# Optimization experiments

Hardware: AMD Instinct MI355X
Metric: run time of the kernel (lower is better)

Reference implementation:

```python
"""One inference step of a 4-layer hybrid streaming encoder trunk (chunk-causal, CHUNK=64).

Layer i: x += Mixer_{i mod 2}(RMSNorm(x)); x += CrossAttn(RMSNorm(x), memory); x += SwiGLU(RMSNorm(x)).
Mixer 0 = forgetting attention (FoX, per-frame causal, cumulative log-forget bias, output gate).
Mixer 1 = multi-head latent attention (DeepSeek-V3 style, compressed KV latent + decoupled rotary key),
          block-causal chunk mask.
Final RMSNorm on the output.

Inputs:
  x_prompt (BATCH, SEQ, D)             first SEQ frames of BATCH new streams (positions 0..SEQ-1)
  x_sample (DEC_BATCH, DEC_SEQ, D)     next frames of running streams (positions PAST_LEN..)
  mem_prompt (BATCH, N_MEM, D)         memory tokens of the prompt group
  cache_fox_k / cache_fox_v (N_FOX, DEC_BATCH, PAST_LEN, FOX_HEADS, FOX_HEAD_DIM)
  cache_fox_logf (N_FOX, DEC_BATCH, PAST_LEN, FOX_HEADS)   log forget value per cached row/head
  cache_mla_ckv (N_MLA, DEC_BATCH, PAST_LEN, MLA_KV_LORA)  normalised compressed latent
  cache_mla_krope (N_MLA, DEC_BATCH, PAST_LEN, MLA_ROPE)   rotated decoupled key
  cache_mem_k / cache_mem_v (DEPTH, DEC_BATCH, N_MEM, X_HEADS, X_HEAD_DIM)
  followed by the shared weights.

Returns the tuple:
  (y_prompt (BATCH, SEQ, D), y_sample (DEC_BATCH, DEC_SEQ, D),
   fox_k_p, fox_v_p (N_FOX, BATCH, SEQ, FOX_HEADS, FOX_HEAD_DIM), fox_logf_p (N_FOX, BATCH, SEQ, FOX_HEADS),
   mla_ckv_p (N_MLA, BATCH, SEQ, MLA_KV_LORA), mla_krope_p (N_MLA, BATCH, SEQ, MLA_ROPE),
   mem_k_p, mem_v_p (DEPTH, BATCH, N_MEM, X_HEADS, X_HEAD_DIM),
   fox_k_s, fox_v_s (N_FOX, DEC_BATCH, DEC_SEQ, FOX_HEADS, FOX_HEAD_DIM), fox_logf_s (N_FOX, DEC_BATCH, DEC_SEQ, FOX_HEADS),
   mla_ckv_s (N_MLA, DEC_BATCH, DEC_SEQ, MLA_KV_LORA), mla_krope_s (N_MLA, DEC_BATCH, DEC_SEQ, MLA_ROPE))
"""
import jax, jax.numpy as jnp
from jax import lax

D_MODEL = 1024
BATCH = 8
SEQ = 4096
DEPTH = 4
DEC_BATCH = 32
DEC_SEQ = 16
PAST_LEN = 2048

CHUNK = 64
Q_BLOCK = 128
N_MEM = 256
EPS = 1e-6
FOX_HEADS = 16
FOX_HEAD_DIM = D_MODEL // FOX_HEADS
FOX_WIDTH = FOX_HEADS * FOX_HEAD_DIM
FOX_IN = 3 * FOX_WIDTH + FOX_HEADS + FOX_WIDTH
FOX_SCALE = FOX_HEAD_DIM ** -0.5
MLA_HEADS = 16
MLA_NOPE = 64
MLA_ROPE = 32
MLA_V = 64
MLA_Q_LORA = 384
MLA_KV_LORA = 256
MLA_DOWN = MLA_Q_LORA + MLA_KV_LORA + MLA_ROPE
MLA_SCALE = (MLA_NOPE + MLA_ROPE) ** -0.5
ROPE_THETA = 10000.0
X_HEADS = 4
X_HEAD_DIM = D_MODEL // X_HEADS
X_WIDTH = X_HEADS * X_HEAD_DIM
X_SCALE = X_HEAD_DIM ** -0.5
D_FF = ((8 * D_MODEL + 3 * 256 - 1) // (3 * 256)) * 256
N_FOX = (DEPTH + 1) // 2
N_MLA = DEPTH // 2


def rms_normalize(x):
    x32 = x.astype(jnp.float32)
    return (x32 * lax.rsqrt(jnp.mean(x32 * x32, axis=-1, keepdims=True) + EPS)).astype(x.dtype)


def rmsnorm(x, g):
    return rms_normalize(x) * g


def rope(x, pos):
    half = x.shape[-1] // 2
    inv = ROPE_THETA ** (-jnp.arange(half, dtype=jnp.float32) / half)
    ang = pos.astype(jnp.float32)[:, None] * inv[None, :]
    if x.ndim == 4:
        ang = ang[:, None, :]
    cos, sin = jnp.cos(ang), jnp.sin(ang)
    x1 = x[..., :half].astype(jnp.float32)
    x2 = x[..., half:].astype(jnp.float32)
    return jnp.concatenate([x1 * cos - x2 * sin, x1 * sin + x2 * cos], axis=-1).astype(x.dtype)


def masked_softmax(scores, mask):
    return jax.nn.softmax(jnp.where(mask, scores, -jnp.inf), axis=-1)


def sweep_query_blocks(block_fn, q_arrays, q_pos):
    t = q_pos.shape[0]
    if t <= Q_BLOCK:
        return block_fn(*q_arrays, q_pos)
    nb = t // Q_BLOCK
    blocks = tuple(jnp.moveaxis(a.reshape((a.shape[0], nb, Q_BLOCK) + a.shape[2:]), 1, 0) for a in q_arrays)
    out = lax.map(lambda args: block_fn(*args), blocks + (q_pos.reshape(nb, Q_BLOCK),))
    out = jnp.moveaxis(out, 0, 1)
    return out.reshape((out.shape[0], t) + out.shape[3:])


def fox_mixer(h, q_pos, past, w_in, b_f, w_out):
    b, t, _ = h.shape
    proj = h @ w_in
    q, k, v, f_pre, gate = jnp.split(proj, [FOX_WIDTH, 2 * FOX_WIDTH, 3 * FOX_WIDTH, 3 * FOX_WIDTH + FOX_HEADS], axis=-1)
    q = q.reshape(b, t, FOX_HEADS, FOX_HEAD_DIM)
    k = k.reshape(b, t, FOX_HEADS, FOX_HEAD_DIM)
    v = v.reshape(b, t, FOX_HEADS, FOX_HEAD_DIM)
    logf = jax.nn.log_sigmoid((f_pre + b_f).astype(jnp.float32))
    if past is None:
        k_all, v_all, lf_all, k_pos = k, v, logf, q_pos
    else:
        k_all = jnp.concatenate([past[0], k], axis=1)
        v_all = jnp.concatenate([past[1], v], axis=1)
        lf_all = jnp.concatenate([past[2].astype(jnp.float32), logf], axis=1)
        k_pos = jnp.arange(k_all.shape[1], dtype=jnp.int32)
    cum = jnp.cumsum(lf_all, axis=1)
    ck = jnp.moveaxis(cum, 1, 2)[:, :, None, :]
    cq_all = cum[:, -t:]

    def block(qb, cqb, pq):
        s = jnp.einsum('bqhd,bkhd->bhqk', qb, k_all).astype(jnp.float32) * FOX_SCALE
        s = s + jnp.moveaxis(cqb, 1, 2)[..., None] - ck
        mask = k_pos[None, :] <= pq[:, None]
        p = masked_softmax(s, mask).astype(v_all.dtype)
        return jnp.einsum('bhqk,bkhd->bqhd', p, v_all)

    o = sweep_query_blocks(block, (q, cq_all), q_pos)
    o = o.reshape(b, t, FOX_WIDTH) * jax.nn.sigmoid(gate)
    return o @ w_out, (k, v, logf.astype(h.dtype))


def mla_mixer(h, q_pos, past, w_a, g_q, g_kv, w_qb, w_kvb, w_out):
    b, t, _ = h.shape
    a = h @ w_a
    c_q, c_kv, k_r = jnp.split(a, [MLA_Q_LORA, MLA_Q_LORA + MLA_KV_LORA], axis=-1)
    q = (rmsnorm(c_q, g_q) @ w_qb).reshape(b, t, MLA_HEADS, MLA_NOPE + MLA_ROPE)
    q_nope, q_rope = jnp.split(q, [MLA_NOPE], axis=-1)
    q_rope = rope(q_rope, q_pos)
    c_kv = rmsnorm(c_kv, g_kv)
    k_r = rope(k_r, q_pos)
    if past is None:
        ckv_all, kr_all, k_pos = c_kv, k_r, q_pos
    else:
        ckv_all = jnp.concatenate([past[0], c_kv], axis=1)
        kr_all = jnp.concatenate([past[1], k_r], axis=1)
        k_pos = jnp.arange(ckv_all.shape[1], dtype=jnp.int32)
    kv = (ckv_all @ w_kvb).reshape(b, ckv_all.shape[1], MLA_HEADS, MLA_NOPE + MLA_V)
    k_nope, v = jnp.split(kv, [MLA_NOPE], axis=-1)
    k_chunk = k_pos // CHUNK

    def block(qn, qr, pq):
        s = (jnp.einsum('bqhn,bkhn->bhqk', qn, k_nope)
             + jnp.einsum('bqhr,bkr->bhqk', qr, kr_all)).astype(jnp.float32) * MLA_SCALE
        mask = k_chunk[None, :] <= (pq // CHUNK)[:, None]
        p = masked_softmax(s, mask).astype(v.dtype)
        return jnp.einsum('bhqk,bkhd->bqhd', p, v)

    o = sweep_query_blocks(block, (q_nope, q_rope), q_pos)
    return o.reshape(b, t, MLA_HEADS * MLA_V) @ w_out, (c_kv, k_r)


def memory_kv(mem, g_mem, w_x_kv):
    m_l = rms_normalize(mem)[None] * g_mem[:, None, None, :]
    kv = jnp.einsum('lbnd,lde->lbne', m_l, w_x_kv)
    k, v = jnp.split(kv, 2, axis=-1)
    shp = (DEPTH, mem.shape[0], mem.shape[1], X_HEADS, X_HEAD_DIM)
    return k.reshape(shp), v.reshape(shp)


def cross_attn(h, mk, mv, w_q, w_o):
    b, t, _ = h.shape
    q = (h @ w_q).reshape(b, t, X_HEADS, X_HEAD_DIM)
    s = jnp.einsum('bqhd,bkhd->bhqk', q, mk).astype(jnp.float32) * X_SCALE
    p = jax.nn.softmax(s, axis=-1).astype(mv.dtype)
    o = jnp.einsum('bhqk,bkhd->bqhd', p, mv).reshape(b, t, X_WIDTH)
    return o @ w_o


def swiglu(h, w_gu, w_down):
    g, u = jnp.split(h @ w_gu, 2, axis=-1)
    return (jax.nn.silu(g) * u) @ w_down


def trunk(x, q_pos, fox_past, mla_past, mem_k, mem_v,
          g_mix, g_cross, g_ffn, g_final,
          w_fox_in, b_fox_f, w_fox_out,
          w_mla_a, g_mla_q, g_mla_kv, w_mla_qb, w_mla_kvb, w_mla_out,
          w_x_q, w_x_o, w_ffn_gu, w_ffn_down):
    fox_k, fox_v, fox_lf, mla_c, mla_r = [], [], [], [], []
    for i in range(DEPTH):
        j = i // 2
        h = rmsnorm(x, g_mix[i])
        if i % 2 == 0:
            past = None if fox_past is None else (fox_past[0][j], fox_past[1][j], fox_past[2][j])
            o, st = fox_mixer(h, q_pos, past, w_fox_in[j], b_fox_f[j], w_fox_out[j])
            fox_k.append(st[0]); fox_v.append(st[1]); fox_lf.append(st[2])
        else:
            past = None if mla_past is None else (mla_past[0][j], mla_past[1][j])
            o, st = mla_mixer(h, q_pos, past, w_mla_a[j], g_mla_q[j], g_mla_kv[j],
                              w_mla_qb[j], w_mla_kvb[j], w_mla_out[j])
            mla_c.append(st[0]); mla_r.append(st[1])
        x = x + o
        x = x + cross_attn(rmsnorm(x, g_cross[i]), mem_k[i], mem_v[i], w_x_q[i], w_x_o[i])
        x = x + swiglu(rmsnorm(x, g_ffn[i]), w_ffn_gu[i], w_ffn_down[i])
    y = rmsnorm(x, g_final)
    return y, jnp.stack(fox_k), jnp.stack(fox_v), jnp.stack(fox_lf), jnp.stack(mla_c), jnp.stack(mla_r)


def setup_inputs(seed: int = 0) -> dict:
    key = jax.random.key(seed)
    ks = iter(jax.random.split(key, 40))
    f32 = jnp.float32

    def nrm(shape, scale=1.0):
        return jax.random.normal(next(ks), shape, f32) * scale

    def gain(shape):
        return 1.0 + 0.05 * nrm(shape)

    d = D_MODEL
    return {
        "x_prompt": nrm((BATCH, SEQ, d)),
        "x_sample": nrm((DEC_BATCH, DEC_SEQ, d)),
        "mem_prompt": nrm((BATCH, N_MEM, d)),
        "cache_fox_k": nrm((N_FOX, DEC_BATCH, PAST_LEN, FOX_HEADS, FOX_HEAD_DIM)),
        "cache_fox_v": nrm((N_FOX, DEC_BATCH, PAST_LEN, FOX_HEADS, FOX_HEAD_DIM)),
        "cache_fox_logf": jax.nn.log_sigmoid(3.0 + 0.5 * nrm((N_FOX, DEC_BATCH, PAST_LEN, FOX_HEADS))),
        "cache_mla_ckv": nrm((N_MLA, DEC_BATCH, PAST_LEN, MLA_KV_LORA)),
        "cache_mla_krope": nrm((N_MLA, DEC_BATCH, PAST_LEN, MLA_ROPE)),
        "cache_mem_k": nrm((DEPTH, DEC_BATCH, N_MEM, X_HEADS, X_HEAD_DIM)),
        "cache_mem_v": nrm((DEPTH, DEC_BATCH, N_MEM, X_HEADS, X_HEAD_DIM)),
        "g_mix": gain((DEPTH, d)),
        "g_cross": gain((DEPTH, d)),
        "g_mem": gain((DEPTH, d)),
        "g_ffn": gain((DEPTH, d)),
        "g_final": gain((d,)),
        "w_fox_in": nrm((N_FOX, d, FOX_IN), d ** -0.5),
        "b_fox_f": 3.0 + 0.5 * nrm((N_FOX, FOX_HEADS)),
        "w_fox_out": nrm((N_FOX, FOX_WIDTH, d), FOX_WIDTH ** -0.5),
        "w_mla_a": nrm((N_MLA, d, MLA_DOWN), d ** -0.5),
        "g_mla_q": gain((N_MLA, MLA_Q_LORA)),
        "g_mla_kv": gain((N_MLA, MLA_KV_LORA)),
        "w_mla_qb": nrm((N_MLA, MLA_Q_LORA, MLA_HEADS * (MLA_NOPE + MLA_ROPE)), MLA_Q_LORA ** -0.5),
        "w_mla_kvb": nrm((N_MLA, MLA_KV_LORA, MLA_HEADS * (MLA_NOPE + MLA_V)), MLA_KV_LORA ** -0.5),
        "w_mla_out": nrm((N_MLA, MLA_HEADS * MLA_V, d), (MLA_HEADS * MLA_V) ** -0.5),
        "w_x_q": nrm((DEPTH, d, X_WIDTH), d ** -0.5),
        "w_x_kv": nrm((DEPTH, d, 2 * X_WIDTH), d ** -0.5),
        "w_x_o": nrm((DEPTH, X_WIDTH, d), X_WIDTH ** -0.5),
        "w_ffn_gu": nrm((DEPTH, d, 2 * D_FF), d ** -0.5),
        "w_ffn_down": nrm((DEPTH, D_FF, d), D_FF ** -0.5),
    }


def reference(x_prompt, x_sample, mem_prompt, cache_fox_k, cache_fox_v, cache_fox_logf,
              cache_mla_ckv, cache_mla_krope, cache_mem_k, cache_mem_v,
              g_mix, g_cross, g_mem, g_ffn, g_final,
              w_fox_in, b_fox_f, w_fox_out,
              w_mla_a, g_mla_q, g_mla_kv, w_mla_qb, w_mla_kvb, w_mla_out,
              w_x_q, w_x_kv, w_x_o, w_ffn_gu, w_ffn_down):
    mem_k_p, mem_v_p = memory_kv(mem_prompt, g_mem, w_x_kv)
    pos_p = jnp.arange(x_prompt.shape[1], dtype=jnp.int32)
    y_prompt, fk_p, fv_p, fl_p, mc_p, mr_p = trunk(
        x_prompt, pos_p, None, None, mem_k_p, mem_v_p,
        g_mix, g_cross, g_ffn, g_final, w_fox_in, b_fox_f, w_fox_out,
        w_mla_a, g_mla_q, g_mla_kv, w_mla_qb, w_mla_kvb, w_mla_out,
        w_x_q, w_x_o, w_ffn_gu, w_ffn_down)
    past_len = cache_fox_k.shape[2]
    pos_s = past_len + jnp.arange(x_sample.shape[1], dtype=jnp.int32)
    y_sample, fk_s, fv_s, fl_s, mc_s, mr_s = trunk(
        x_sample, pos_s, (cache_fox_k, cache_fox_v, cache_fox_logf), (cache_mla_ckv, cache_mla_krope),
        cache_mem_k, cache_mem_v,
        g_mix, g_cross, g_ffn, g_final, w_fox_in, b_fox_f, w_fox_out,
        w_mla_a, g_mla_q, g_mla_kv, w_mla_qb, w_mla_kvb, w_mla_out,
        w_x_q, w_x_o, w_ffn_gu, w_ffn_down)
    return (y_prompt, y_sample,
            fk_p, fv_p, fl_p, mc_p, mr_p, mem_k_p, mem_v_p,
            fk_s, fv_s, fl_s, mc_s, mr_s)
```

## Files before the change

kernel.hip:

```cpp
#include <hip/hip_runtime.h>
#include <cstdint>
#include <cstdio>
#include <cmath>

constexpr int D = 1024, MP = 32768, MS = 512, MT = MP + MS, SEQ = 4096, NBP = 8, NBS = 32, DSEQ = 16, PAST = 2048, NMEM = 256;
constexpr int DFF = 2816, KPAD = 2112;
constexpr float EPS = 1e-6f, LOG2E = 1.4426950408889634f;
constexpr float C2_FOX = 0.125f * LOG2E, C2_MLA = 0.10206207261596575f * LOG2E, C2_X = 0.0625f * LOG2E;

constexpr size_t O_Y = 0;
constexpr size_t O_FKP = (size_t)MT * D;
constexpr size_t O_FVP = O_FKP + (size_t)2 * MP * 1024;
constexpr size_t O_FLP = O_FVP + (size_t)2 * MP * 1024;
constexpr size_t O_MCP = O_FLP + (size_t)2 * MP * 16;
constexpr size_t O_MRP = O_MCP + (size_t)2 * MP * 256;
constexpr size_t O_MKP = O_MRP + (size_t)2 * MP * 32;
constexpr size_t O_MVP = O_MKP + (size_t)4 * 2048 * 1024;
constexpr size_t O_FKS = O_MVP + (size_t)4 * 2048 * 1024;
constexpr size_t O_FVS = O_FKS + (size_t)2 * MS * 1024;
constexpr size_t O_FLS = O_FVS + (size_t)2 * MS * 1024;
constexpr size_t O_MCS = O_FLS + (size_t)2 * MS * 16;
constexpr size_t O_MRS = O_MCS + (size_t)2 * MS * 256;
constexpr size_t O_END = O_MRS + (size_t)2 * MS * 32;

enum { I_XP = 0, I_XS, I_MEM, I_CFK, I_CFV, I_CFL, I_CCKV, I_CKR, I_CMK, I_CMV, I_GMIX, I_GCROSS, I_GMEM, I_GFFN, I_GFINAL,
       I_WFI, I_BFF, I_WFO, I_WMA, I_GMQ, I_GMKV, I_WMQB, I_WMKVB, I_WMO, I_WXQ, I_WXKV, I_WXO, I_WGU, I_WDN, N_IN };


constexpr size_t al256(size_t x) { return (x + 255) & ~(size_t)255; }
constexpr size_t WS_CTL = 0, CTL_ZERO_BYTES = 1u << 20;
constexpr size_t WS_WFI = 2u << 20;
constexpr size_t WS_WFO = WS_WFI + (size_t)2 * 4352 * 1024 * 2;
constexpr size_t WS_WMA = WS_WFO + (size_t)2 * 1024 * 1024 * 2;
constexpr size_t WS_WMQ = WS_WMA + (size_t)2 * 768 * 1024 * 2;
constexpr size_t WS_WMKV = WS_WMQ + (size_t)2 * 1536 * 384 * 2;
constexpr size_t WS_WMKVR = WS_WMKV + (size_t)2 * 2048 * 256 * 2;
constexpr size_t WS_WKN = WS_WMKVR + (size_t)2 * 2048 * 256 * 2;
constexpr size_t WS_WMO = WS_WKN + (size_t)2 * 256 * 2048 * 2;
constexpr size_t WS_WXQ = WS_WMO + (size_t)2 * 1024 * 1024 * 2;
constexpr size_t WS_WXO = WS_WXQ + (size_t)4 * 1024 * 1024 * 2;
constexpr size_t WS_WXKV = WS_WXO + (size_t)4 * 1024 * 1024 * 2;
constexpr size_t WS_WGU = WS_WXKV + (size_t)4 * 2048 * 1024 * 2;
constexpr size_t WS_WDN = WS_WGU + (size_t)4 * 5632 * 1024 * 2;
constexpr size_t WS_WFF = WS_WDN + (size_t)4 * 1024 * 2816 * 2;
constexpr size_t WS_ROPC = WS_WFF + (size_t)2 * 16 * 1024 * 4;
constexpr size_t WS_ROPS = WS_ROPC + (size_t)4096 * 16 * 4;
constexpr size_t WS_XB = WS_ROPS + (size_t)4096 * 16 * 4;
constexpr size_t WS_SSQ = WS_XB + (size_t)MT * 1024 * 2;
constexpr size_t WS_R1 = al256(WS_SSQ + (size_t)MT * 16 * 4);
constexpr size_t SZ_ACT = (size_t)MT * 1024 * 2;
constexpr size_t WS_QF = WS_R1, WS_KF = WS_R1 + SZ_ACT, WS_VF = WS_R1 + 2 * SZ_ACT, WS_GF = WS_R1 + 3 * SZ_ACT;
constexpr size_t WS_QM = WS_R1, WS_KVM = al256(WS_R1 + (size_t)MT * 1536 * 2);
static_assert(WS_KVM + (size_t)MP * 2048 * 2 <= WS_R1 + 4 * SZ_ACT, "MLA overlay fits");
constexpr size_t WS_OM = WS_R1 + 4 * SZ_ACT;
constexpr size_t WS_LFR = WS_OM + SZ_ACT;
constexpr size_t WS_CB = WS_LFR + (size_t)MT * 16 * 4;
constexpr size_t WS_CBS = WS_CB + (size_t)8 * 16 * 4096 * 4;
constexpr size_t WS_CKVU = al256(WS_CBS + (size_t)32 * 16 * 2080 * 4);
constexpr size_t WS_CKVUB = WS_CKVU + (size_t)MT * 256 * 4;
constexpr size_t WS_SSQKV = WS_CKVUB + (size_t)MT * 256 * 2;
constexpr size_t WS_CQ = WS_SSQKV + (size_t)MT * 4 * 4;
constexpr size_t WS_SSQQ = WS_CQ + (size_t)MT * 384 * 2;
constexpr size_t WS_KRB = WS_SSQQ + (size_t)MT * 8 * 4;
constexpr size_t WS_QA = al256(WS_KRB + (size_t)MT * 32 * 2);
constexpr size_t WS_PART = al256(WS_QA + (size_t)288 * 256 * 288 * 2);
constexpr size_t WS_QX = al256(WS_PART + (size_t)32 * 9 * 256 * 264 * 4);
constexpr size_t WS_MB = WS_QX + SZ_ACT;
constexpr size_t WS_MKB = WS_MB + (size_t)2048 * 1024 * 2;
constexpr size_t WS_MVB = WS_MKB + (size_t)4 * 2048 * 1024 * 2;
constexpr size_t WS_HB = WS_MVB + (size_t)4 * 2048 * 1024 * 2;
constexpr size_t WS_END = WS_HB + (size_t)MT * DFF * 2;
constexpr int CW_BAR = 4096;

namespace pg8 {
#define PG8_LAS __attribute__((address_space(3)))
typedef unsigned short bf16_t;
typedef short bf16x8 __attribute__((ext_vector_type(8)));
typedef float f32x4 __attribute__((ext_vector_type(4)));
typedef unsigned u32x4 __attribute__((ext_vector_type(4)));
constexpr int BM = 256, BK = 64, HALF = 128, HTB = HALF * BK * 2  , STAGE_BYTES = 8 * HTB, NXCD = 8, WGM = 8;

__host__ __device__ __forceinline__ int lds_byte(int r, int c) { const int st = (r >> 4) * 2 + (c >> 5), rr = r & 15, cc = c & 31, ob = rr * 64 + cc * 2; return st * 1024 + (ob ^ (((ob >> 9) & 1) << 5)); }
__host__ __device__ __forceinline__ void stage_rc(int b, int& R, int& C) { const int st = b / 1024, sb = b % 1024, swz = sb ^ (((sb >> 9) & 1) << 5); R = (st >> 1) * 16 + swz / 64; C = (st & 1) * 32 + (swz % 64) / 2; }
__host__ __device__ __forceinline__ int perm32(int rho) { const int n = rho >> 4, i = rho & 15; return 8 * (i >> 2) + 4 * n + (i & 3); }

struct Unit { int pm, pn; };
struct Gemm { const bf16_t* A; const bf16_t* Bt; int M, N, K; };

struct StaticOrder {
    int nM, nN, nwg, G, c;
    __host__ __device__ void init(int M, int N, int G_, int c_) { nM = M / BM; nN = N / BM; nwg = nM * nN; G = G_; c = c_; }
    __host__ __device__ bool next(int i, Unit& u) const {
        const long L = (long)i * G + c; if (L >= nwg) return false;
        int wgid = (int)L; { const int q = nwg / NXCD, r = nwg % NXCD, xcd = wgid % NXCD, off = wgid / NXCD; wgid = (xcd < r ? xcd * (q + 1) : r * (q + 1) + (xcd - r) * q) + off; }
        const int nig = WGM * nN, gid = wgid / nig, fm = gid * WGM, gsz = (nM - fm) < WGM ? (nM - fm) : WGM;
        u.pm = fm + ((wgid % nig) % gsz); u.pn = (wgid % nig) / gsz; return true;
    }
    __device__ __forceinline__ void a_ready(const Unit&) const {}
    __device__ __forceinline__ void done(const Unit&) const {}
};

typedef unsigned u32x2 __attribute__((ext_vector_type(2)));
typedef float f32x2v __attribute__((ext_vector_type(2)));
typedef __bf16 bf16x2_t __attribute__((ext_vector_type(2)));
__device__ __forceinline__ unsigned pk_bf16(float lo, float hi) { f32x2v v = {lo, hi}; bf16x2_t b = __builtin_convertvector(v, bf16x2_t); return __builtin_bit_cast(unsigned, b); }
__device__ __forceinline__ u32x2 pk4(f32x4 v) { u32x2 w; w.x = pk_bf16(v[0], v[1]); w.y = pk_bf16(v[2], v[3]); return w; }
__device__ __forceinline__ float dot4(f32x4 v) { return (v[0] * v[0] + v[1] * v[1]) + (v[2] * v[2] + v[3] * v[3]); }
__device__ __forceinline__ float sigm(float z) { return __builtin_amdgcn_rcpf(1.0f + __builtin_amdgcn_exp2f(-z * LOG2E)); }
#define EPI_FENCE() asm volatile("" ::: "memory")
__device__ __forceinline__ int pg8_tid() { int t = threadIdx.x; asm volatile("" : "+v"(t)); return t; }

struct RowScale { const float* p; int stride; int ngrp; float inv_n;
    __device__ __forceinline__ float get(int row, int fq) const {
        float s = 0.f; if (fq < ngrp) { const f32x4 v = *(const f32x4*)(p + (size_t)row * stride + 4 * fq); s = (v[0] + v[1]) + (v[2] + v[3]); }
        s += __shfl_xor(s, 16); s += __shfl_xor(s, 32); return rsqrtf(s * inv_n + EPS); }
    __device__ __forceinline__ void get8(int row0, int fq, float (&r)[2][4]) const {
        float s[2][4];
#pragma unroll
        for (int ai = 0; ai < 2; ++ai)
#pragma unroll
            for (int m = 0; m < 4; ++m) { s[ai][m] = 0.f; if (fq < ngrp) { const f32x4 v = *(const f32x4*)(p + (size_t)(row0 + ai * HALF + m * 16) * stride + 4 * fq); s[ai][m] = (v[0] + v[1]) + (v[2] + v[3]); } }
#pragma unroll
        for (int ai = 0; ai < 2; ++ai)
#pragma unroll
            for (int m = 0; m < 4; ++m) { float t = s[ai][m]; t += __shfl_xor(t, 16); t += __shfl_xor(t, 32); r[ai][m] = rsqrtf(t * inv_n + EPS); }
    } };
__device__ __forceinline__ int row_pos(int row) { return row < MP ? (row & (SEQ - 1)) : PAST + ((row - MP) & (DSEQ - 1)); }

struct EpiFoxIn { static constexpr bool PERM = false, AFTER_DRAIN = false;
    RowScale rs; unsigned char* ws; float* out; const float* bff; int L;
    __device__ __forceinline__ void operator()(const f32x4 (&acc)[2][2][4][2], const Unit& u, int wr, int wc, int, int) const { const int lane_ = pg8_tid() & 63, fr = lane_ & 15, fq = lane_ >> 4; float rsv[2][4]; rs.get8(u.pm * BM + wr * 64 + fr, fq, rsv);
        const int typ = u.pn >> 2, colt = (u.pn & 3) * 256 + wc * 32 + 4 * fq;
        bf16_t* QF = (bf16_t*)(ws + WS_QF); float* kp = out + O_FKP + (size_t)L * MP * 1024; float* ks = out + O_FKS + (size_t)L * MS * 1024;
#pragma unroll
        for (int ai = 0; ai < 2; ++ai)
#pragma unroll
            for (int m = 0; m < 4; ++m) { const int row = u.pm * BM + ai * HALF + wr * 64 + m * 16 + fr; float r = rsv[ai][m];
                if (typ == 0) { r *= C2_FOX;
#pragma unroll
                    for (int bj = 0; bj < 2; ++bj)
#pragma unroll
                        for (int n = 0; n < 2; ++n) *(u32x2*)(QF + (size_t)row * 1024 + colt + bj * HALF + n * 16) = pk4(acc[ai][bj][m][n] * r);
                } else if (typ == 3) {
#pragma unroll
                    for (int bj = 0; bj < 2; ++bj)
#pragma unroll
                        for (int n = 0; n < 2; ++n) { f32x4 v = acc[ai][bj][m][n] * r; v[0] = sigm(v[0]); v[1] = sigm(v[1]); v[2] = sigm(v[2]); v[3] = sigm(v[3]);
                            *(u32x2*)(QF + 3 * (SZ_ACT / 2) + (size_t)row * 1024 + colt + bj * HALF + n * 16) = pk4(v); }
                } else if (typ == 4) {
                    if (wc == 0) { const f32x4 bb = *(const f32x4*)(bff + 4 * fq); f32x4 lf;
#pragma unroll
                        for (int i = 0; i < 4; ++i) { const float z = acc[ai][0][m][0][i] * r + bb[i]; lf[i] = fminf(z, 0.f) - log1pf(expf(-fabsf(z))); }
                        *(f32x4*)((float*)(ws + WS_LFR) + (size_t)row * 16 + 4 * fq) = lf;
                        float* F = (row < MP) ? out + O_FLP + ((size_t)L * MP + row) * 16 : out + O_FLS + ((size_t)L * MS + (row - MP)) * 16;
                        *(f32x4*)(F + 4 * fq) = lf; }
                } else { bf16_t* B = QF + (size_t)typ * (SZ_ACT / 2);
                    float* F = (row < MP) ? kp + (size_t)(typ - 1) * 2 * MP * 1024 + (size_t)row * 1024 : ks + (size_t)(typ - 1) * 2 * MS * 1024 + (size_t)(row - MP) * 1024;
#pragma unroll
                    for (int bj = 0; bj < 2; ++bj)
#pragma unroll
                        for (int n = 0; n < 2; ++n) { const f32x4 v = acc[ai][bj][m][n] * r; const int c = colt + bj * HALF + n * 16;
                            *(f32x4*)(F + c) = v; *(u32x2*)(B + (size_t)row * 1024 + c) = pk4(v); }
                }
                if (m & 1) EPI_FENCE(); }
    }
};
struct EpiResid { static constexpr bool PERM = true, AFTER_DRAIN = false;
    const float* xin_p; const float* xin_s; int first; bf16_t* xb; float* ssq;
    __device__ __forceinline__ void operator()(const f32x4 (&acc)[2][2][4][2], const Unit& u, int wr, int wc, int, int) const { const int lane_ = pg8_tid() & 63, fr = lane_ & 15, fq = lane_ >> 4;
        const int col0 = u.pn * BM + wc * 32 + 8 * fq;
#pragma unroll
        for (int ai = 0; ai < 2; ++ai) {
            f32x4 xo[4][2][2];
#pragma unroll
            for (int m = 0; m < 4; ++m) { const int row = u.pm * BM + ai * HALF + wr * 64 + m * 16 + fr;
                if (first) { const float* xi = (row < MP) ? xin_p + (size_t)row * 1024 : xin_s + (size_t)(row - MP) * 1024;
#pragma unroll
                    for (int bj = 0; bj < 2; ++bj)
#pragma unroll
                        for (int n = 0; n < 2; ++n) xo[m][bj][n] = *(const f32x4*)(xi + col0 + bj * HALF + n * 4);
                } else {
#pragma unroll
                    for (int bj = 0; bj < 2; ++bj) { const u32x4 w = *(const u32x4*)(xb + (size_t)row * 1024 + col0 + bj * HALF);
                        xo[m][bj][0] = (f32x4){__builtin_bit_cast(float, w.x << 16), __builtin_bit_cast(float, w.x & 0xffff0000u), __builtin_bit_cast(float, w.y << 16), __builtin_bit_cast(float, w.y & 0xffff0000u)};
                        xo[m][bj][1] = (f32x4){__builtin_bit_cast(float, w.z << 16), __builtin_bit_cast(float, w.z & 0xffff0000u), __builtin_bit_cast(float, w.w << 16), __builtin_bit_cast(float, w.w & 0xffff0000u)}; } } }
#pragma unroll
            for (int m = 0; m < 4; ++m) { const int row = u.pm * BM + ai * HALF + wr * 64 + m * 16 + fr; float sq = 0.f;
#pragma unroll
                for (int bj = 0; bj < 2; ++bj) { const int c = col0 + bj * HALF; const f32x4 x0 = xo[m][bj][0] + acc[ai][bj][m][0], x1 = xo[m][bj][1] + acc[ai][bj][m][1];
                    sq += dot4(x0) + dot4(x1);
                    const u32x2 w0 = pk4(x0), w1 = pk4(x1); *(u32x4*)(xb + (size_t)row * 1024 + c) = (u32x4){w0.x, w0.y, w1.x, w1.y}; }
                sq += __shfl_xor(sq, 16); sq += __shfl_xor(sq, 32);
                if (fq == 0) ssq[(size_t)row * 16 + u.pn * 4 + wc] = sq; }
            EPI_FENCE(); }
    }
};
struct EpiScaleBf16 { static constexpr bool PERM = true, AFTER_DRAIN = false;
    RowScale rs; bf16_t* O; int ldc; float scale;
    __device__ __forceinline__ void operator()(const f32x4 (&acc)[2][2][4][2], const Unit& u, int wr, int wc, int, int) const { const int lane_ = pg8_tid() & 63, fr = lane_ & 15, fq = lane_ >> 4; float rsv[2][4]; rs.get8(u.pm * BM + wr * 64 + fr, fq, rsv);
        const int col0 = u.pn * BM + wc * 32 + 8 * fq;
#pragma unroll
        for (int ai = 0; ai < 2; ++ai)
#pragma unroll
            for (int m = 0; m < 4; ++m) { const int row = u.pm * BM + ai * HALF + wr * 64 + m * 16 + fr; const float r = rsv[ai][m] * scale;
#pragma unroll
                for (int bj = 0; bj < 2; ++bj) { const u32x2 w0 = pk4(acc[ai][bj][m][0] * r), w1 = pk4(acc[ai][bj][m][1] * r);
                    *(u32x4*)(O + (size_t)row * ldc + col0 + bj * HALF) = (u32x4){w0.x, w0.y, w1.x, w1.y}; }
                if (m & 1) EPI_FENCE(); }
    }
};
struct EpiSwiglu { static constexpr bool PERM = true, AFTER_DRAIN = false;
    RowScale rs; bf16_t* HB;
    __device__ __forceinline__ void operator()(const f32x4 (&acc)[2][2][4][2], const Unit& u, int wr, int wc, int, int) const { const int lane_ = pg8_tid() & 63, fr = lane_ & 15, fq = lane_ >> 4; float rsv[2][4]; rs.get8(u.pm * BM + wr * 64 + fr, fq, rsv);
        const int col0 = u.pn * HALF + wc * 32 + 8 * fq;
#pragma unroll
        for (int ai = 0; ai < 2; ++ai)
#pragma unroll
            for (int m = 0; m < 4; ++m) { const int row = u.pm * BM + ai * HALF + wr * 64 + m * 16 + fr; const float r = rsv[ai][m]; u32x4 w;
#pragma unroll
                for (int n = 0; n < 2; ++n) { const f32x4 g = acc[ai][0][m][n] * r, uu = acc[ai][1][m][n] * r; f32x4 h;
#pragma unroll
                    for (int i = 0; i < 4; ++i) h[i] = g[i] * sigm(g[i]) * uu[i];
                    const u32x2 hw = pk4(h); if (n == 0) { w.x = hw.x; w.y = hw.y; } else { w.z = hw.x; w.w = hw.y; } }
                *(u32x4*)(HB + (size_t)row * DFF + col0) = w;
                if (m & 1) EPI_FENCE(); }
    }
};
struct EpiMlaA { static constexpr bool PERM = false, AFTER_DRAIN = false;
    RowScale rs; float* ckvu; bf16_t* ckvub; float* ssqkv; bf16_t* cq; float* ssqq; bf16_t* krb; float *mrp, *mrs; const float *ropc, *rops;
    __device__ __forceinline__ void operator()(const f32x4 (&acc)[2][2][4][2], const Unit& u, int wr, int wc, int, int) const { const int lane_ = pg8_tid() & 63, fr = lane_ & 15, fq = lane_ >> 4; float rsv[2][4]; rs.get8(u.pm * BM + wr * 64 + fr, fq, rsv);
        const int cw = wc * 32 + 4 * fq;
#pragma unroll
        for (int ai = 0; ai < 2; ++ai)
#pragma unroll
            for (int m = 0; m < 4; ++m) { const int row = u.pm * BM + ai * HALF + wr * 64 + m * 16 + fr; const float r = rsv[ai][m];
                if (u.pn == 0) { float sq = 0.f;
#pragma unroll
                    for (int bj = 0; bj < 2; ++bj)
#pragma unroll
                        for (int n = 0; n < 2; ++n) { const int c = cw + bj * HALF + n * 16; const f32x4 v = acc[ai][bj][m][n] * r;
                            *(f32x4*)(ckvu + (size_t)row * 256 + c) = v; *(u32x2*)(ckvub + (size_t)row * 256 + c) = pk4(v); sq += dot4(v); }
                    sq += __shfl_xor(sq, 16); sq += __shfl_xor(sq, 32); if (fq == 0) ssqkv[(size_t)row * 4 + wc] = sq;
                } else if (u.pn == 1) { float sq = 0.f;
#pragma unroll
                    for (int bj = 0; bj < 2; ++bj)
#pragma unroll
                        for (int n = 0; n < 2; ++n) { const int c = cw + bj * HALF + n * 16; const f32x4 v = acc[ai][bj][m][n] * r;
                            *(u32x2*)(cq + (size_t)row * 384 + c) = pk4(v); sq += dot4(v); }
                    sq += __shfl_xor(sq, 16); sq += __shfl_xor(sq, 32); if (fq == 0) ssqq[(size_t)row * 8 + wc] = sq;
                } else { float sq = 0.f;
#pragma unroll
                    for (int n = 0; n < 2; ++n) { const int c = 256 + cw + n * 16; const f32x4 v = acc[ai][0][m][n] * r;
                        *(u32x2*)(cq + (size_t)row * 384 + c) = pk4(v); sq += dot4(v); }
                    sq += __shfl_xor(sq, 16); sq += __shfl_xor(sq, 32); if (fq == 0) ssqq[(size_t)row * 8 + 4 + wc] = sq;
                    if (wc == 0) { const int pos = row_pos(row); const f32x4 cs = *(const f32x4*)(ropc + pos * 16 + 4 * fq), sn = *(const f32x4*)(rops + pos * 16 + 4 * fq);
                        const f32x4 x1 = acc[ai][1][m][0] * r, x2 = acc[ai][1][m][1] * r; const f32x4 o1 = x1 * cs - x2 * sn, o2 = x1 * sn + x2 * cs;
                        *(u32x2*)(krb + (size_t)row * 32 + 4 * fq) = pk4(o1); *(u32x2*)(krb + (size_t)row * 32 + 16 + 4 * fq) = pk4(o2);
                        float* F = (row < MP) ? mrp + (size_t)row * 32 : mrs + (size_t)(row - MP) * 32;
                        *(f32x4*)(F + 4 * fq) = o1; *(f32x4*)(F + 16 + 4 * fq) = o2; }
                }
                if (m & 1) EPI_FENCE(); }
    }
};
struct EpiMlaQ { static constexpr bool PERM = false, AFTER_DRAIN = false;
    RowScale rs; bf16_t* QM; const float *ropc, *rops;
    __device__ __forceinline__ void operator()(const f32x4 (&acc)[2][2][4][2], const Unit& u, int wr, int wc, int, int) const { const int lane_ = pg8_tid() & 63, fr = lane_ & 15, fq = lane_ >> 4; float rsv[2][4]; rs.get8(u.pm * BM + wr * 64 + fr, fq, rsv);
#pragma unroll
        for (int ai = 0; ai < 2; ++ai)
#pragma unroll
            for (int m = 0; m < 4; ++m) { const int row = u.pm * BM + ai * HALF + wr * 64 + m * 16 + fr; const float r = rsv[ai][m] * C2_MLA;
                const int pos = row_pos(row);
#pragma unroll
                for (int bj = 0; bj < 2; ++bj) { const int g32 = u.pn * 8 + bj * 4 + wc; const int c = g32 * 32 + 4 * fq; bf16_t* o = QM + (size_t)row * 1536 + c;
                    if ((g32 % 3) == 2) { const f32x4 cs = *(const f32x4*)(ropc + pos * 16 + 4 * fq), sn = *(const f32x4*)(rops + pos * 16 + 4 * fq);
                        const f32x4 x1 = acc[ai][bj][m][0] * r, x2 = acc[ai][bj][m][1] * r;
                        *(u32x2*)(o) = pk4(x1 * cs - x2 * sn); *(u32x2*)(o + 16) = pk4(x1 * sn + x2 * cs);
                    } else { *(u32x2*)(o) = pk4(acc[ai][bj][m][0] * r); *(u32x2*)(o + 16) = pk4(acc[ai][bj][m][1] * r); } }
                EPI_FENCE(); }
    }
};
struct EpiMemKV { static constexpr bool PERM = false, AFTER_DRAIN = false;
    float* outk; float* outv; bf16_t* MKB; bf16_t* MVB;
    __device__ __forceinline__ void operator()(const f32x4 (&acc)[2][2][4][2], const Unit& u, int wr, int wc, int, int) const { const int lane_ = pg8_tid() & 63, fr = lane_ & 15, fq = lane_ >> 4;
        const int l = u.pn >> 3, cw0 = (u.pn & 7) * 256; const bool isv = cw0 >= 1024; const int cbase = (cw0 & 1023) + wc * 32 + 4 * fq;
#pragma unroll
        for (int ai = 0; ai < 2; ++ai)
#pragma unroll
            for (int m = 0; m < 4; ++m) { const int row = u.pm * BM + ai * HALF + wr * 64 + m * 16 + fr; const int b = row >> 8, nn = row & 255;
#pragma unroll
                for (int bj = 0; bj < 2; ++bj)
#pragma unroll
                    for (int n = 0; n < 2; ++n) { const int c = cbase + bj * HALF + n * 16; const f32x4 v = acc[ai][bj][m][n]; const size_t o = ((size_t)l * 2048 + row) * 1024 + c;
                        if (!isv) { *(f32x4*)(outk + o) = v; *(u32x2*)(MKB + o) = pk4(v); } else { *(f32x4*)(outv + o) = v; *(u32x2*)(MVB + o) = pk4(v); } }
                if (m & 1) EPI_FENCE(); }
    }
};

template <class Epi, class Sched, bool ALIGN_EPI = false, bool SP2 = false>
__device__ __forceinline__ void gemm_phase(PG8_LAS unsigned char* lds, const Gemm g, const Sched& S, const Epi& E) {
    const int tid = pg8_tid(), wid = __builtin_amdgcn_readfirstlane(tid >> 6), lane = tid & 63, wr = wid >> 2, wc = wid & 3, fr = lane & 15, fq = lane >> 4;
    const int K = g.K, nt = K / BK;
    unsigned voffA[2], voffB[2];
#pragma unroll
    for (int i = 0; i < 2; ++i) { int R, C; stage_rc(tid * 16 + i * 8192, R, C); const int Rb = Epi::PERM ? ((R & ~31) + perm32(R & 31)) : R;
        voffA[i] = (unsigned)(R * K + C) * 2u; voffB[i] = (unsigned)(Rb * K + C) * 2u; }
    const size_t kstep = (size_t)(BK * 2);
    const size_t hstep = (size_t)HALF * K * 2;
    const size_t tstep = 2 * hstep;
    const unsigned ldsw = (unsigned)wid * 1024u;
    const int aoff = lds_byte(wr * 64 + fr, fq * 8), boff = lds_byte(wc * 32 + fr, fq * 8);
#define PG8_SA(b, h) (((b) * 2 + (h)) * HTB)
#define PG8_SB(b, h) ((4 + (b) * 2 + (h)) * HTB)
#define PG8_STAGE(bufoff, gbase, voff) do { _Pragma("unroll") for (int _i = 0; _i < 2; ++_i) \
        __builtin_amdgcn_global_load_lds((const unsigned*)((const char*)(gbase) + (voff)[_i]), (PG8_LAS unsigned*)(lds + (bufoff) + ldsw + _i * 8192), 16, 0, 0); } while (0)
#define PG8_LDA(dst, b, h) do { _Pragma("unroll") for (int m = 0; m < 4; ++m) _Pragma("unroll") for (int k = 0; k < 2; ++k) dst[m][k] = *(const PG8_LAS bf16x8*)(lds + PG8_SA(b, h) + aoff + m * 2048 + k * 1024); } while (0)
#define PG8_LDB(dst, b, h) do { _Pragma("unroll") for (int n = 0; n < 2; ++n) _Pragma("unroll") for (int k = 0; k < 2; ++k) dst[n][k] = *(const PG8_LAS bf16x8*)(lds + PG8_SB(b, h) + boff + n * 2048 + k * 1024); } while (0)
#define PG8_MMA(ai, bj, At, Bt) do { __builtin_amdgcn_s_setprio(1); _Pragma("unroll") for (int m = 0; m < 4; ++m) _Pragma("unroll") for (int n = 0; n < 2; ++n) _Pragma("unroll") for (int k = 0; k < 2; ++k) \
        acc[ai][bj][m][n] = __builtin_amdgcn_mfma_f32_16x16x32_bf16(Bt[n][k], At[m][k], acc[ai][bj][m][n], 0, 0, 0); __builtin_amdgcn_s_setprio(0); } while (0)
#define PG8_WAIT_V(n) asm volatile("s_waitcnt vmcnt(" #n ")" ::: "memory")
#define PG8_WAIT_L(n) asm volatile("s_waitcnt lgkmcnt(" #n ")" ::: "memory")
#define PG8_BAR __builtin_amdgcn_s_barrier()
#define PG8_SCHED __builtin_amdgcn_sched_barrier(0)
    Unit cur, nxt; int ui = 0;
    if (!S.next(0, cur)) return;
    f32x4 acc[2][2][4][2];
#pragma unroll
    for (int a = 0; a < 2; ++a)
#pragma unroll
        for (int b = 0; b < 2; ++b)
#pragma unroll
            for (int m = 0; m < 4; ++m)
#pragma unroll
                for (int n = 0; n < 2; ++n) acc[a][b][m][n] = (f32x4){0.f, 0.f, 0.f, 0.f};
    bf16x8 At[4][2], B0[2][2], B1[2][2];
    const char* cA = (const char*)g.A + (size_t)cur.pm * tstep; const char* cB = (const char*)g.Bt + (size_t)cur.pn * tstep;
    S.a_ready(cur);
    if constexpr (SP2) {
        PG8_STAGE(PG8_SB(0, 0), cB, voffB); PG8_STAGE(PG8_SB(0, 1), cB + hstep, voffB); PG8_STAGE(PG8_SA(0, 0), cA, voffA); PG8_STAGE(PG8_SA(0, 1), cA + hstep, voffA);
        if (wr == 1) PG8_BAR;
        PG8_WAIT_V(2); PG8_BAR;
        PG8_STAGE(PG8_SB(1, 0), cB + kstep, voffB); PG8_STAGE(PG8_SA(1, 0), cA + kstep, voffA); PG8_STAGE(PG8_SB(1, 1), cB + hstep + kstep, voffB);
        PG8_WAIT_V(6); PG8_BAR;
    } else {
        PG8_STAGE(PG8_SB(0, 0), cB, voffB); PG8_STAGE(PG8_SA(0, 0), cA, voffA); PG8_STAGE(PG8_SB(0, 1), cB + hstep, voffB); PG8_STAGE(PG8_SA(0, 1), cA + hstep, voffA);
        if (wr == 1) PG8_BAR;
        PG8_WAIT_V(4); PG8_BAR;
        PG8_STAGE(PG8_SB(1, 0), cB + kstep, voffB); PG8_STAGE(PG8_SA(1, 0), cA + kstep, voffA); PG8_STAGE(PG8_SB(1, 1), cB + hstep + kstep, voffB);
        PG8_WAIT_V(6); PG8_BAR;
    }
    for (;;) {
        const bool has_next = S.next(ui + 1, nxt);
        const char* nA = has_next ? (const char*)g.A + (size_t)nxt.pm * tstep : cA; const char* nB = has_next ? (const char*)g.Bt + (size_t)nxt.pn * tstep : cB;
        for (int t = 0; t < nt; t += 2) {
            const bool last = (t == nt - 2);
            const char* a1 = cA + (size_t)(t + 1) * kstep;
            const char* a2 = last ? nA : cA + (size_t)(t + 2) * kstep; const char* b2 = last ? nB : cB + (size_t)(t + 2) * kstep;
            const char* a3 = a2 + kstep; const char* b3 = b2 + kstep;
            if (last && has_next) S.a_ready(nxt);
            if constexpr (SP2) {
            PG8_LDB(B0, 0, 0); PG8_LDB(B1, 0, 1); PG8_SCHED; PG8_LDA(At, 0, 0); PG8_STAGE(PG8_SA(1, 1), a1 + hstep, voffA);
            PG8_WAIT_V(8); PG8_WAIT_L(0); PG8_BAR; PG8_MMA(0, 0, At, B0); PG8_MMA(0, 1, At, B1); PG8_BAR; PG8_SCHED;
            PG8_LDA(At, 0, 1); PG8_STAGE(PG8_SB(0, 0), b2, voffB); PG8_STAGE(PG8_SB(0, 1), b2 + hstep, voffB); PG8_STAGE(PG8_SA(0, 0), a2, voffA);
            PG8_WAIT_V(8); PG8_WAIT_L(0); PG8_BAR; PG8_MMA(1, 0, At, B0); PG8_MMA(1, 1, At, B1); PG8_BAR; PG8_SCHED;
            PG8_LDB(B0, 1, 0); PG8_LDB(B1, 1, 1); PG8_SCHED; PG8_LDA(At, 1, 0); PG8_STAGE(PG8_SA(0, 1), a2 + hstep, voffA);
            PG8_WAIT_V(8); PG8_WAIT_L(0); PG8_BAR; PG8_MMA(0, 0, At, B0); PG8_MMA(0, 1, At, B1); PG8_BAR; PG8_SCHED;
            PG8_LDA(At, 1, 1); PG8_STAGE(PG8_SB(1, 0), b3, voffB); PG8_STAGE(PG8_SB(1, 1), b3 + hstep, voffB); PG8_STAGE(PG8_SA(1, 0), a3, voffA);
            PG8_WAIT_V(8); PG8_WAIT_L(0); PG8_BAR; PG8_MMA(1, 0, At, B0); PG8_MMA(1, 1, At, B1); PG8_BAR; PG8_SCHED;
            } else {
            PG8_LDB(B0, 0, 0); PG8_SCHED; PG8_LDA(At, 0, 0); PG8_STAGE(PG8_SA(1, 1), a1 + hstep, voffA);
            PG8_WAIT_L(8); PG8_BAR; PG8_WAIT_L(0); PG8_MMA(0, 0, At, B0); PG8_BAR; PG8_SCHED;
            PG8_LDB(B1, 0, 1); PG8_STAGE(PG8_SB(0, 0), b2, voffB);
            PG8_BAR; PG8_WAIT_L(0); PG8_MMA(0, 1, At, B1); PG8_BAR;
            PG8_LDA(At, 0, 1); PG8_STAGE(PG8_SA(0, 0), a2, voffA);
            PG8_BAR; PG8_WAIT_L(0); PG8_MMA(1, 0, At, B0); PG8_BAR; PG8_SCHED;
            PG8_STAGE(PG8_SB(0, 1), b2 + hstep, voffB);
            PG8_WAIT_V(6); PG8_BAR; PG8_MMA(1, 1, At, B1); PG8_BAR;
            PG8_LDB(B0, 1, 0); PG8_SCHED; PG8_LDA(At, 1, 0); PG8_STAGE(PG8_SA(0, 1), a2 + hstep, voffA);
            PG8_WAIT_L(8); PG8_BAR; PG8_WAIT_L(0); PG8_MMA(0, 0, At, B0); PG8_BAR; PG8_SCHED;
            PG8_LDB(B1, 1, 1); PG8_STAGE(PG8_SB(1, 0), b3, voffB);
            PG8_BAR; PG8_WAIT_L(0); PG8_MMA(0, 1, At, B1); PG8_BAR;
            PG8_LDA(At, 1, 1); PG8_STAGE(PG8_SA(1, 0), a3, voffA);
            PG8_BAR; PG8_WAIT_L(0); PG8_MMA(1, 0, At, B0); PG8_BAR; PG8_SCHED;
            PG8_STAGE(PG8_SB(1, 1), b3 + hstep, voffB);
            PG8_WAIT_V(6); PG8_BAR; PG8_MMA(1, 1, At, B1); PG8_BAR;
            }
        }
        if constexpr (ALIGN_EPI) { if (wr == 0) PG8_BAR; }
        if constexpr (!Epi::AFTER_DRAIN) { E(acc, cur, wr, wc, fr, fq); S.done(cur); }
        if (!has_next) break;
#pragma unroll
        for (int a = 0; a < 2; ++a)
#pragma unroll
            for (int b = 0; b < 2; ++b)
#pragma unroll
                for (int m = 0; m < 4; ++m)
#pragma unroll
                    for (int n = 0; n < 2; ++n) acc[a][b][m][n] = (f32x4){0.f, 0.f, 0.f, 0.f};
        cur = nxt; cA = nA; cB = nB; ++ui;
        if constexpr (ALIGN_EPI) { if (wr == 1) PG8_BAR; }
    }
    PG8_WAIT_V(0);
    if constexpr (!ALIGN_EPI) { if (wr == 0) PG8_BAR; }
    PG8_BAR;
    if constexpr (Epi::AFTER_DRAIN) { E.fused(acc, cur, wr, wc, fr, fq, lds, wid, lane); S.done(cur); }
#undef PG8_SA
#undef PG8_SB
#undef PG8_STAGE
#undef PG8_LDA
#undef PG8_LDB
#undef PG8_MMA
#undef PG8_WAIT_V
#undef PG8_WAIT_L
#undef PG8_BAR
#undef PG8_SCHED
}
}

#define GAS __attribute__((address_space(1)))
#define LAS __attribute__((address_space(3)))
typedef unsigned short bf16;
typedef float f32x4 __attribute__((ext_vector_type(4)));
typedef float f32x16 __attribute__((ext_vector_type(16)));
typedef short bf16x8 __attribute__((ext_vector_type(8)));
typedef short s16x4 __attribute__((ext_vector_type(4)));
typedef unsigned u32x4 __attribute__((ext_vector_type(4)));
typedef unsigned u32x2 __attribute__((ext_vector_type(2)));
typedef GAS unsigned gu32;
#define RLX_AGENT __ATOMIC_RELAXED, __HIP_MEMORY_SCOPE_AGENT
#define LDS_WAIT() asm volatile("s_waitcnt lgkmcnt(0)" ::: "memory")
#define VM_WAIT() asm volatile("s_waitcnt vmcnt(0)" ::: "memory")
__device__ __forceinline__ unsigned pk2(float lo, float hi) { return pg8::pk_bf16(lo, hi); }
__device__ __forceinline__ float bf2f(unsigned short b) { return __builtin_bit_cast(float, (unsigned)b << 16); }
__device__ __forceinline__ float ex2(float x) { return __builtin_amdgcn_exp2f(x); }
__device__ __forceinline__ float wave_sum(float v) {
#pragma unroll
    for (int o = 1; o < 64; o <<= 1) v += __shfl_xor(v, o);
    return v;
}

namespace fa {
constexpr int KSLOT = 12288, VSLOT = 8192;
constexpr int L_K = 0, L_V = 2 * KSLOT, L_WS = L_V + 2 * VSLOT, L_OST = L_WS + 8 * 64 * 4, L_BYTES = L_OST + 8 * 32 * 64 * 4;
constexpr int L_WS2 = L_V + 3 * VSLOT, L_CB2 = L_WS2 + 8 * 128 * 4, L_OST2 = L_CB2 + 512, L_QR2 = L_OST2 + 8 * 4096, L_BYTES2 = L_QR2 + 8 * 4096;
__device__ __forceinline__ int crow(int r, int hi) { return (r & 3) + 8 * (r >> 2) + 4 * hi; }
__device__ __forceinline__ void glds16(const void* gsrc, unsigned lds_dst) { unsigned keep;
    asm volatile("s_mov_b32 %0, m0\n\ts_mov_b32 m0, %2\n\ts_nop 0\n\tglobal_load_lds_dwordx4 %1, off\n\ts_mov_b32 m0, %0" : "=&s"(keep) : "v"(gsrc), "s"(lds_dst) : "memory"); }
#define FA_WAIT_BAR() asm volatile("s_waitcnt vmcnt(0) lgkmcnt(0)\n\ts_barrier" ::: "memory")
#define FA_SBAR() __builtin_amdgcn_sched_barrier(0)
template <int ND0> __device__ __forceinline__ void qkt(f32x16& p0, f32x16& p1, const LAS char* kp, const bf16x8* qr) {
    p0 = f32x16{}; p1 = f32x16{};
#pragma unroll
    for (int d0 = 0; d0 < ND0; ++d0) {
        const bf16x8 b0 = *(const LAS bf16x8*)(kp + d0 * 2048);
        const bf16x8 b1 = *(const LAS bf16x8*)(kp + d0 * 2048 + 512);
        p0 = __builtin_amdgcn_mfma_f32_32x32x16_bf16(b0, qr[d0], p0, 0, 0, 0); p1 = __builtin_amdgcn_mfma_f32_32x32x16_bf16(b1, qr[d0], p1, 0, 0, 0); }
}
__device__ __forceinline__ float max3f(float a, float b, float c) { float r; asm("v_max3_f32 %0, %1, %2, %3" : "=v"(r) : "v"(a), "v"(b), "v"(c)); return r; }
__device__ __forceinline__ float max2f(float a, float b) { float r; asm("v_max_f32_e32 %0, %1, %2" : "=v"(r) : "v"(a), "v"(b)); return r; }
__device__ __forceinline__ float rowmax_a(const f32x16& p0, const f32x16& p1) {
    float a = max3f(p0[0], p0[1], p1[0]), b = max3f(p0[2], p0[3], p1[1]); a = max3f(a, p1[2], p1[3]);
#pragma unroll
    for (int r = 4; r < 16; r += 4) { a = max3f(a, p0[r], p0[r + 1]); b = max3f(b, p0[r + 2], p0[r + 3]); a = max3f(a, p1[r], p1[r + 1]); b = max3f(b, p1[r + 2], p1[r + 3]); }
    const float m = max2f(a, b);
    auto rr = __builtin_amdgcn_permlane32_swap(__float_as_uint(m), __float_as_uint(m), false, false);
    return max2f(__uint_as_float(rr[0]), __uint_as_float(rr[1]));
}
__device__ __forceinline__ float rowmax(const f32x16& p0, const f32x16& p1) {
    float a = __builtin_fmaxf(p0[0], p1[0]);
#pragma unroll
    for (int r = 1; r < 16; ++r) a = __builtin_fmaxf(a, __builtin_fmaxf(p0[r], p1[r]));
    auto rr = __builtin_amdgcn_permlane32_swap(__float_as_uint(a), __float_as_uint(a), false, false);
    return __builtin_fmaxf(__uint_as_float(rr[0]), __uint_as_float(rr[1]));
}
__device__ __forceinline__ void pv(f32x16* o, int vb, bf16x8 pa0, bf16x8 pa1, bf16x8 pa2, bf16x8 pa3) {
#pragma unroll
    for (int d0 = 0; d0 < 2; ++d0) { s16x4 lo[4], hi[4];
#pragma unroll
        for (int ks = 0; ks < 4; ++ks) {
            asm volatile("ds_read_b64_tr_b16 %0,%1 offset:%c2" : "=&v"(lo[ks]) : "v"(vb), "i"(d0 * 4096 + ks * 1024) : "memory");
            asm volatile("ds_read_b64_tr_b16 %0,%1 offset:%c2" : "=&v"(hi[ks]) : "v"(vb), "i"(d0 * 4096 + ks * 1024 + 512) : "memory"); }
        asm volatile("s_waitcnt lgkmcnt(0)" ::: "memory"); FA_SBAR();
#define FA_PK(k) (bf16x8){lo[k][0], lo[k][1], lo[k][2], lo[k][3], hi[k][0], hi[k][1], hi[k][2], hi[k][3]}
        o[d0] = __builtin_amdgcn_mfma_f32_32x32x16_bf16(pa0, FA_PK(0), o[d0], 0, 0, 0);
        o[d0] = __builtin_amdgcn_mfma_f32_32x32x16_bf16(pa1, FA_PK(1), o[d0], 0, 0, 0);
        o[d0] = __builtin_amdgcn_mfma_f32_32x32x16_bf16(pa2, FA_PK(2), o[d0], 0, 0, 0);
        o[d0] = __builtin_amdgcn_mfma_f32_32x32x16_bf16(pa3, FA_PK(3), o[d0], 0, 0, 0);
#undef FA_PK
    }
}
struct Args { const bf16* Q; int qpitch, qcol; const bf16* K; int kpitch, kcol; const bf16* K2; const bf16* V; int vpitch, vcol; bf16* O; int ocol; const bf16* G; const float* CB; };
template <int MODE> __device__ __forceinline__ void unit(const Args& A, long rowbase, int qb, LAS char* lds, unsigned lds0) {
    constexpr int ND0 = MODE ? 6 : 4;
    const int tid = pg8::pg8_tid(), lane = tid & 63, r32 = lane & 31, hi = lane >> 5; const int wid = __builtin_amdgcn_readfirstlane(tid >> 6);
    const int q0 = qb * 256, NT = q0 / 64 + 4, nt_w = MODE ? (q0 / 64 + (wid >> 1) + 1) : NT;
    const bf16* Qw = A.Q + (rowbase + q0 + wid * 32 + r32) * A.qpitch + A.qcol + hi * 8;
    bf16x8 qr[ND0];
#pragma unroll
    for (int d0 = 0; d0 < ND0; ++d0) qr[d0] = *(const bf16x8*)(Qw + d0 * 16);
    const bf16* ksrc = A.K + (rowbase + lane) * A.kpitch + A.kcol + wid * 8;
    const bf16* ksrc2 = MODE ? A.K2 + (rowbase + lane) * 32 + (wid & 3) * 8 : nullptr;
    const bf16* vsrc = A.V + (rowbase + 16 * (wid & 3) + (lane >> 2)) * A.vpitch + A.vcol + (wid >> 2) * 32 + (lane & 3) * 8;
#define FA_DMA(t, slot) do { \
        glds16(ksrc + (long)(t) * 64 * A.kpitch, (unsigned)__builtin_amdgcn_readfirstlane(lds0 + L_K + (slot) * KSLOT + wid * 1024)); \
        if (MODE && wid < 4) glds16(ksrc2 + (long)(t) * 64 * 32, (unsigned)__builtin_amdgcn_readfirstlane(lds0 + L_K + (slot) * KSLOT + (8 + wid) * 1024)); \
        glds16(vsrc + (long)(t) * 64 * A.vpitch, (unsigned)__builtin_amdgcn_readfirstlane(lds0 + L_V + (slot) * VSLOT + wid * 1024)); } while (0)
    LAS float* wsf = (LAS float*)(lds + L_WS) + wid * 64;
    const int vb0 = (int)(lds0 + L_V) + ((lane >> 4) & 1) * 32 + (lane & 3) * 8 + (4 * hi + ((lane & 15) >> 2)) * 64;
    float m = -1e30f, l = 0.f; f32x16 o[2]; o[0] = f32x16{}; o[1] = f32x16{};
    FA_DMA(0, 0);
    for (int t = 0; t < NT; ++t) {
        FA_WAIT_BAR();
        if (t + 1 < NT) FA_DMA(t + 1, (t + 1) & 1);
        if (t < nt_w) {
            const int slot = t & 1;
            f32x16 p0, p1; qkt<ND0>(p0, p1, lds + L_K + slot * KSLOT + hi * 1024 + r32 * 16, qr);
            if (MODE == 0) {
                const float* cb = A.CB + t * 64 + 4 * hi;
#pragma unroll
                for (int g4 = 0; g4 < 4; ++g4) { const f32x4 b0 = *(const f32x4*)(cb + 8 * g4), b1 = *(const f32x4*)(cb + 32 + 8 * g4);
#pragma unroll
                    for (int i = 0; i < 4; ++i) { p0[4 * g4 + i] += b0[i]; p1[4 * g4 + i] += b1[i]; } }
                const int jb = t - (NT - 4);
                if (jb >= 0) { const int qrel = wid * 32 + r32, kb = 64 * jb + 4 * hi;
#pragma unroll
                    for (int r = 0; r < 16; ++r) { const int kv = kb + (r & 3) + 8 * (r >> 2); if (kv > qrel) p0[r] = -INFINITY; if (kv + 32 > qrel) p1[r] = -INFINITY; } }
            }
            const float rm = rowmax(p0, p1);
            const float mn = __builtin_fmaxf(m, rm), alpha = ex2(m - mn); m = mn;
            float sacc = 0.f;
#pragma unroll
            for (int r = 0; r < 16; ++r) { p0[r] = ex2(p0[r] - mn); p1[r] = ex2(p1[r] - mn); sacc += p0[r] + p1[r]; }
            l = l * alpha + sacc;
            if (hi == 0) wsf[r32] = alpha;
#pragma unroll
            for (int r = 0; r < 16; ++r) { const float a = wsf[crow(r, hi)]; o[0][r] *= a; o[1][r] *= a; }
            u32x4 pw0, pw1, pw2, pw3;
            pw0 = (u32x4){pk2(p0[0], p0[1]), pk2(p0[2], p0[3]), pk2(p0[4], p0[5]), pk2(p0[6], p0[7])};
            pw1 = (u32x4){pk2(p0[8], p0[9]), pk2(p0[10], p0[11]), pk2(p0[12], p0[13]), pk2(p0[14], p0[15])};
            pw2 = (u32x4){pk2(p1[0], p1[1]), pk2(p1[2], p1[3]), pk2(p1[4], p1[5]), pk2(p1[6], p1[7])};
            pw3 = (u32x4){pk2(p1[8], p1[9]), pk2(p1[10], p1[11]), pk2(p1[12], p1[13]), pk2(p1[14], p1[15])};
            FA_SBAR();
            pv(o, vb0 + slot * VSLOT, __builtin_bit_cast(bf16x8, pw0), __builtin_bit_cast(bf16x8, pw1), __builtin_bit_cast(bf16x8, pw2), __builtin_bit_cast(bf16x8, pw3));
        }
    }
    { auto rr = __builtin_amdgcn_permlane32_swap(__float_as_uint(l), __float_as_uint(l), false, false); l = __uint_as_float(rr[0]) + __uint_as_float(rr[1]); }
    if (hi == 0) wsf[32 + r32] = l;
    LAS float* stg = (LAS float*)(lds + L_OST) + wid * 2048;
#pragma unroll
    for (int r = 0; r < 16; ++r) { const int orow = crow(r, hi); const float rl = __builtin_amdgcn_rcpf(wsf[32 + orow]);
        stg[orow * 64 + r32] = o[0][r] * rl; stg[orow * 64 + 32 + r32] = o[1][r] * rl; }
    LDS_WAIT();
#pragma unroll
    for (int i = 0; i < 4; ++i) { const int row = i * 8 + (lane >> 3), ch = lane & 7; const long grow = rowbase + q0 + wid * 32 + row;
        f32x4 a = *(const LAS f32x4*)(stg + row * 64 + ch * 8), b = *(const LAS f32x4*)(stg + row * 64 + ch * 8 + 4);
        if (MODE == 0) { const u32x4 g = *(const u32x4*)(A.G + grow * 1024 + A.ocol + ch * 8);
            a[0] *= __uint_as_float(g.x << 16); a[1] *= __uint_as_float(g.x & 0xffff0000u); a[2] *= __uint_as_float(g.y << 16); a[3] *= __uint_as_float(g.y & 0xffff0000u);
            b[0] *= __uint_as_float(g.z << 16); b[1] *= __uint_as_float(g.z & 0xffff0000u); b[2] *= __uint_as_float(g.w << 16); b[3] *= __uint_as_float(g.w & 0xffff0000u); }
        const u32x4 w = (u32x4){pk2(a[0], a[1]), pk2(a[2], a[3]), pk2(b[0], b[1]), pk2(b[2], b[3])};
        *(u32x4*)(A.O + grow * 1024 + A.ocol + ch * 8) = w; }
    asm volatile("s_waitcnt lgkmcnt(0)\n\ts_barrier" ::: "memory");
#undef FA_DMA
}

#ifndef FA_STAG_FOX
#define FA_STAG_FOX 1
#endif
#ifndef FA_STAG_MLA
#define FA_STAG_MLA 1
#endif
#ifndef FA_PROBE_VALU
#define FA_PROBE_VALU 0
#endif
__device__ __forceinline__ void glds4(const void* gsrc, unsigned lds_dst) { unsigned keep;
    asm volatile("s_mov_b32 %0, m0\n\ts_mov_b32 m0, %2\n\ts_nop 0\n\tglobal_load_lds_dword %1, off\n\ts_mov_b32 m0, %0" : "=&s"(keep) : "v"(gsrc), "s"(lds_dst) : "memory"); }
__device__ __forceinline__ s16x4 vtr(const LAS char* p) { typedef short v4i16_t __attribute__((ext_vector_type(4))); return __builtin_bit_cast(s16x4, __builtin_amdgcn_ds_read_tr16_b64_v4i16((LAS v4i16_t*)p)); }
template <int MODE, bool DIAG> __device__ __forceinline__ void tile_qs(const LAS char* kp, const bf16x8 (&qr)[2][4], const LAS char* qrl, const LAS float* cbl, int r32, int hi,
                                                                     float (&m)[2], float (&l)[2], f32x16 (&o)[2][2], LAS float* wsf, u32x4 (&pw)[2][4]) {
    constexpr int ND0 = MODE ? 6 : 4;
    f32x16 p[2][2];
    if (MODE == 0) {
#pragma unroll
        for (int g4 = 0; g4 < 4; ++g4) { const f32x4 b0 = *(const LAS f32x4*)(cbl + 4 * hi + 8 * g4), b1 = *(const LAS f32x4*)(cbl + 32 + 4 * hi + 8 * g4);
#pragma unroll
            for (int i = 0; i < 4; ++i) { p[0][0][4 * g4 + i] = b0[i]; p[0][1][4 * g4 + i] = b1[i]; } }
        p[1][0] = p[0][0]; p[1][1] = p[0][1];
    } else {
#pragma unroll
        for (int b2 = 0; b2 < 2; ++b2) { p[b2][0] = f32x16{}; p[b2][1] = f32x16{}; }
    }
    bf16x8 qx[2][2];
    if (MODE) {
#pragma unroll
        for (int b2 = 0; b2 < 2; ++b2) { qx[b2][0] = *(const LAS bf16x8*)(qrl + (b2 * 2) * 1024); qx[b2][1] = *(const LAS bf16x8*)(qrl + (b2 * 2 + 1) * 1024); } }
#pragma unroll
    for (int d0 = 0; d0 < ND0; ++d0) { const bf16x8 k0 = *(const LAS bf16x8*)(kp + d0 * 2048), k1 = *(const LAS bf16x8*)(kp + d0 * 2048 + 512);
#pragma unroll
        for (int b2 = 0; b2 < 2; ++b2) { const bf16x8 qv = (d0 < 4) ? qr[b2][d0 & 3] : qx[b2][d0 & 1];
            p[b2][0] = __builtin_amdgcn_mfma_f32_32x32x16_bf16(k0, qv, p[b2][0], 0, 0, 0); p[b2][1] = __builtin_amdgcn_mfma_f32_32x32x16_bf16(k1, qv, p[b2][1], 0, 0, 0); } }
    if (MODE == 0 && DIAG) {
#pragma unroll
        for (int b2 = 0; b2 < 2; ++b2) { const int qrel = 32 * b2 + r32;
#pragma unroll
            for (int r = 0; r < 16; ++r) { const int kv = 4 * hi + (r & 3) + 8 * (r >> 2); if (kv > qrel) p[b2][0][r] = -INFINITY; if (kv + 32 > qrel) p[b2][1][r] = -INFINITY; } } }
    asm volatile("s_nop 15\n\ts_nop 7" : "+v"(p[0][0]), "+v"(p[0][1]), "+v"(p[1][0]), "+v"(p[1][1]));
#if FA_PROBE_VALU
    { float dd[8];
#pragma unroll
      for (int i = 0; i < 8; ++i) dd[i] = m[0] + (float)i;
#pragma unroll
      for (int k = 0; k < FA_PROBE_VALU; ++k)
#pragma unroll
        for (int i = 0; i < 8; ++i) dd[i] = ex2(dd[i]);
#pragma unroll
      for (int i = 0; i < 8; ++i) asm volatile("" :: "v"(dd[i])); }
#endif
#pragma unroll
    for (int b2 = 0; b2 < 2; ++b2) {
        const float rm = rowmax_a(p[b2][0], p[b2][1]);
        const float mn = max2f(m[b2], rm), alpha = ex2(m[b2] - mn); m[b2] = mn;
        typedef float f32x2s __attribute__((ext_vector_type(2))); f32x2s sa2 = {0.f, 0.f};
#pragma unroll
        for (int r = 0; r < 16; ++r) { p[b2][0][r] = ex2(p[b2][0][r] - mn); p[b2][1][r] = ex2(p[b2][1][r] - mn); sa2 += (f32x2s){p[b2][0][r], p[b2][1][r]}; }
        l[b2] = l[b2] * alpha + (sa2[0] + sa2[1]);
#pragma unroll
        for (int r = 0; r < 16; ++r) { o[b2][0][r] *= alpha; o[b2][1][r] *= alpha; }
        pw[b2][0] = (u32x4){pk2(p[b2][0][0], p[b2][0][1]), pk2(p[b2][0][2], p[b2][0][3]), pk2(p[b2][0][4], p[b2][0][5]), pk2(p[b2][0][6], p[b2][0][7])};
        pw[b2][1] = (u32x4){pk2(p[b2][0][8], p[b2][0][9]), pk2(p[b2][0][10], p[b2][0][11]), pk2(p[b2][0][12], p[b2][0][13]), pk2(p[b2][0][14], p[b2][0][15])};
        pw[b2][2] = (u32x4){pk2(p[b2][1][0], p[b2][1][1]), pk2(p[b2][1][2], p[b2][1][3]), pk2(p[b2][1][4], p[b2][1][5]), pk2(p[b2][1][6], p[b2][1][7])};
        pw[b2][3] = (u32x4){pk2(p[b2][1][8], p[b2][1][9]), pk2(p[b2][1][10], p[b2][1][11]), pk2(p[b2][1][12], p[b2][1][13]), pk2(p[b2][1][14], p[b2][1][15])};
    }
}
__device__ __forceinline__ void tile_pv(const LAS char* vp, f32x16 (&o)[2][2], const u32x4 (&pw)[2][4]) {
#pragma unroll
    for (int d0 = 0; d0 < 2; ++d0)
#pragma unroll
        for (int ks = 0; ks < 4; ++ks) { const s16x4 lo = vtr(vp + d0 * 4096 + ks * 1024), hi4 = vtr(vp + d0 * 4096 + ks * 1024 + 512);
            const bf16x8 vf = (bf16x8){lo[0], lo[1], lo[2], lo[3], hi4[0], hi4[1], hi4[2], hi4[3]};
#pragma unroll
            for (int b2 = 0; b2 < 2; ++b2) o[b2][d0] = __builtin_amdgcn_mfma_f32_32x32x16_bf16(vf, __builtin_bit_cast(bf16x8, pw[b2][ks]), o[b2][d0], 0, 0, 0); }
}
template <int MODE> __device__ __forceinline__ void unit2(const Args& A, long rowbase, int qb, LAS char* lds, unsigned lds0) {
    constexpr int ND0 = MODE ? 6 : 4;
    const int tid = pg8::pg8_tid(), lane = tid & 63, r32 = lane & 31, hi = lane >> 5; const int wid = __builtin_amdgcn_readfirstlane(tid >> 6);
    const int q0 = qb * 512, NT = q0 / 64 + 8, nt_w = q0 / 64 + wid + 1;
    bf16x8 qr[2][4];
    LAS char* qrl = lds + L_QR2 + wid * 4096 + lane * 16;
#pragma unroll
    for (int b2 = 0; b2 < 2; ++b2) { const bf16* Qw = A.Q + (rowbase + q0 + wid * 64 + b2 * 32 + r32) * A.qpitch + A.qcol + hi * 8;
#pragma unroll
        for (int d0 = 0; d0 < 4; ++d0) qr[b2][d0] = *(const bf16x8*)(Qw + d0 * 16);
        if (MODE) { *(LAS bf16x8*)(qrl + (b2 * 2) * 1024) = *(const bf16x8*)(Qw + 64); *(LAS bf16x8*)(qrl + (b2 * 2 + 1) * 1024) = *(const bf16x8*)(Qw + 80); } }
    const int koff = lane * A.kpitch + A.kcol + wid * 8, k2off = lane * 32 + (wid & 3) * 8, voff = (16 * (wid & 3) + (lane >> 2)) * A.vpitch + A.vcol + (wid >> 2) * 32 + (lane & 3) * 8;
    const bf16* Kb = A.K + rowbase * A.kpitch; const bf16* K2b = MODE ? A.K2 + rowbase * 32 : nullptr; const bf16* Vb = A.V + rowbase * A.vpitch;
#define FA_DMA(t, slot) do { \
        int ko_ = koff, k2o_ = k2off, vo_ = voff; asm volatile("" : "+v"(ko_), "+v"(k2o_), "+v"(vo_)); \
        glds16(Kb + (long)(t) * 64 * A.kpitch + ko_, (unsigned)__builtin_amdgcn_readfirstlane(lds0 + L_K + (slot) * KSLOT + wid * 1024)); \
        if (MODE && wid < 4) glds16(K2b + (long)(t) * 64 * 32 + k2o_, (unsigned)__builtin_amdgcn_readfirstlane(lds0 + L_K + (slot) * KSLOT + (8 + wid) * 1024)); \
        glds16(Vb + (long)(t) * 64 * A.vpitch + vo_, (unsigned)__builtin_amdgcn_readfirstlane(lds0 + L_V + ((t) % 3) * VSLOT + wid * 1024)); \
        if (!MODE && wid == 4) glds4(A.CB + (t) * 64 + lane, (unsigned)__builtin_amdgcn_readfirstlane(lds0 + L_CB2 + (slot) * 256)); } while (0)
    LAS float* wsf = (LAS float*)(lds + L_WS2) + wid * 128;
    const LAS char* kp0 = lds + L_K + hi * 1024 + r32 * 16;
    const LAS char* vp0 = lds + L_V + ((lane >> 4) & 1) * 32 + (lane & 3) * 8 + (4 * hi + ((lane & 15) >> 2)) * 64;
    float m[2] = {-1e30f, -1e30f}, l[2] = {0.f, 0.f}; f32x16 o[2][2];
#pragma unroll
    for (int b2 = 0; b2 < 2; ++b2) { o[b2][0] = f32x16{}; o[b2][1] = f32x16{}; }
    FA_DMA(0, 0);
    u32x4 pw[2][4];
#define FA_STEP_HEAD(t) FA_WAIT_BAR(); if ((t) + 1 < NT) FA_DMA((t) + 1, ((t) + 1) & 1); const int slot = (t) & 1; const LAS float* cbl = (const LAS float*)(lds + L_CB2 + slot * 256)
    if (wid < 4 || !(MODE ? FA_STAG_MLA : FA_STAG_FOX)) {
        int t = 0;
        for (; t < nt_w - 1; ++t) { FA_STEP_HEAD(t); tile_qs<MODE, false>(kp0 + slot * KSLOT, qr, qrl, cbl, r32, hi, m, l, o, wsf, pw); tile_pv(vp0 + (t % 3) * VSLOT, o, pw); }
        { FA_STEP_HEAD(t); tile_qs<MODE, true>(kp0 + slot * KSLOT, qr, qrl, cbl, r32, hi, m, l, o, wsf, pw); tile_pv(vp0 + (t % 3) * VSLOT, o, pw); ++t; }
        for (; t < NT; ++t) { FA_STEP_HEAD(t); (void)slot; (void)cbl; }
    } else {
        int t = 0;
        if (nt_w > 1) { FA_STEP_HEAD(0); tile_qs<MODE, false>(kp0 + slot * KSLOT, qr, qrl, cbl, r32, hi, m, l, o, wsf, pw); t = 1;
            for (; t < nt_w - 1; ++t) { FA_STEP_HEAD(t); tile_pv(vp0 + ((t - 1) % 3) * VSLOT, o, pw); FA_SBAR(); tile_qs<MODE, false>(kp0 + slot * KSLOT, qr, qrl, cbl, r32, hi, m, l, o, wsf, pw); }
            { FA_STEP_HEAD(t); tile_pv(vp0 + ((t - 1) % 3) * VSLOT, o, pw); FA_SBAR(); tile_qs<MODE, true>(kp0 + slot * KSLOT, qr, qrl, cbl, r32, hi, m, l, o, wsf, pw); ++t; }
        } else { FA_STEP_HEAD(0); tile_qs<MODE, true>(kp0 + slot * KSLOT, qr, qrl, cbl, r32, hi, m, l, o, wsf, pw); t = 1; }
        if (t < NT) { FA_STEP_HEAD(t); (void)slot; (void)cbl; tile_pv(vp0 + ((t - 1) % 3) * VSLOT, o, pw); ++t;
            for (; t < NT; ++t) { FA_STEP_HEAD(t); (void)slot; (void)cbl; } }
        else tile_pv(vp0 + ((NT - 1) % 3) * VSLOT, o, pw);
    }
#undef FA_STEP_HEAD
#pragma unroll
    for (int b2 = 0; b2 < 2; ++b2) {
        float lb = l[b2];
        { auto rr = __builtin_amdgcn_permlane32_swap(__float_as_uint(lb), __float_as_uint(lb), false, false); lb = __uint_as_float(rr[0]) + __uint_as_float(rr[1]); }
        const float rl = __builtin_amdgcn_rcpf(lb); const long grow = rowbase + q0 + wid * 64 + b2 * 32 + r32;
#pragma unroll
        for (int d0 = 0; d0 < 2; ++d0)
#pragma unroll
            for (int g4 = 0; g4 < 4; ++g4) { const int dc = A.ocol + 32 * d0 + 8 * g4 + 4 * hi;
                f32x4 v = (f32x4){o[b2][d0][4 * g4], o[b2][d0][4 * g4 + 1], o[b2][d0][4 * g4 + 2], o[b2][d0][4 * g4 + 3]} * rl;
                if (MODE == 0) { const u32x2 g = *(const u32x2*)(A.G + grow * 1024 + dc);
                    v[0] *= __uint_as_float(g.x << 16); v[1] *= __uint_as_float(g.x & 0xffff0000u); v[2] *= __uint_as_float(g.y << 16); v[3] *= __uint_as_float(g.y & 0xffff0000u); }
                *(u32x2*)(A.O + grow * 1024 + dc) = (u32x2){pk2(v[0], v[1]), pk2(v[2], v[3])}; }
    }
    asm volatile("s_waitcnt lgkmcnt(0)\n\ts_barrier" ::: "memory");
#undef FA_DMA
}
}

namespace a16 {
__device__ __forceinline__ f32x4 mfma16(bf16x8 a, bf16x8 b, f32x4 c) { return __builtin_amdgcn_mfma_f32_16x16x32_bf16(a, b, c, 0, 0, 0); }
template <int NQK, int NDB, class KL, class VL, class SF>
__device__ __forceinline__ void steps(int s0, int s1, const bf16x8 (&qf)[NQK], KL kload, VL vload, SF sfix, float& m, float& l, f32x4 (&o)[NDB], int lane) {
    const int g = lane >> 4;
    for (int s = s0; s < s1; ++s) {
        f32x4 sA = {0.f, 0.f, 0.f, 0.f}, sB = {0.f, 0.f, 0.f, 0.f};
#pragma unroll
        for (int d0 = 0; d0 < NQK; ++d0) { sA = mfma16(kload(s, 0, d0), qf[d0], sA); sB = mfma16(kload(s, 1, d0), qf[d0], sB); }
        sfix(s, sA, sB);
        float mx = __builtin_fmaxf(__builtin_fmaxf(__builtin_fmaxf(sA[0], sA[1]), __builtin_fmaxf(sA[2], sA[3])), __builtin_fmaxf(__builtin_fmaxf(sB[0], sB[1]), __builtin_fmaxf(sB[2], sB[3])));
        mx = __builtin_fmaxf(mx, __shfl_xor(mx, 16)); mx = __builtin_fmaxf(mx, __shfl_xor(mx, 32));
        const float mn = __builtin_fmaxf(m, mx), alpha = ex2(m - mn); m = mn;
        f32x4 pA, pB;
#pragma unroll
        for (int r = 0; r < 4; ++r) { pA[r] = ex2(sA[r] - mn); pB[r] = ex2(sB[r] - mn); }
        float ps = ((pA[0] + pA[1]) + (pA[2] + pA[3])) + ((pB[0] + pB[1]) + (pB[2] + pB[3]));
        ps += __shfl_xor(ps, 16); ps += __shfl_xor(ps, 32);
        l = l * alpha + ps;
        const float a0 = __shfl(alpha, 4 * g), a1 = __shfl(alpha, 4 * g + 1), a2 = __shfl(alpha, 4 * g + 2), a3 = __shfl(alpha, 4 * g + 3);
#pragma unroll
        for (int db = 0; db < NDB; ++db) { o[db][0] *= a0; o[db][1] *= a1; o[db][2] *= a2; o[db][3] *= a3; }
        const u32x4 pw = (u32x4){pk2(pA[0], pA[1]), pk2(pA[2], pA[3]), pk2(pB[0], pB[1]), pk2(pB[2], pB[3])};
        const bf16x8 pf = __builtin_bit_cast(bf16x8, pw);
#pragma unroll
        for (int db = 0; db < NDB; ++db) o[db] = mfma16(pf, vload(s, db), o[db]);
    }
}
__device__ __forceinline__ bf16x8 cvt8(f32x4 a, f32x4 b) { const u32x4 w = (u32x4){pk2(a[0], a[1]), pk2(a[2], a[3]), pk2(b[0], b[1]), pk2(b[2], b[3])}; return __builtin_bit_cast(bf16x8, w); }
__device__ __forceinline__ bf16x8 join8(u32x2 a, u32x2 b) { const u32x4 w = (u32x4){a.x, a.y, b.x, b.y}; return __builtin_bit_cast(bf16x8, w); }
}


namespace xa {
constexpr int TSZ = 16384, L_T = 0, L_WS = 2 * TSZ, L_OST = L_WS + 8 * 64 * 4, L_BYTES = L_OST + 8 * 2048;
#define XA_WAIT_BAR() asm volatile("s_waitcnt vmcnt(0) lgkmcnt(0)\n\ts_barrier" ::: "memory")
template <typename T> __device__ __forceinline__ const T* src_of(const T* Kh, const T* Vh, int pitch, int i, int ci) {
    return (i < 8) ? Kh + (size_t)(32 * i + (ci & 31)) * pitch + (ci >> 5) * 8 : Vh + (size_t)(ci >> 2) * pitch + 32 * (i - 8) + (ci & 3) * 8; }
template <bool F32SRC> __device__ __forceinline__ void unit(const void* Kh_, const void* Vh_, int pitch, const bf16* Q, bf16* O, size_t row0, int hcol, int nvalid_w0, bool only_w0, LAS char* lds, unsigned lds0) {
    const int tid = pg8::pg8_tid(), lane = tid & 63, r32 = lane & 31, hi = lane >> 5; const int wid = __builtin_amdgcn_readfirstlane(tid >> 6);
    const bool active = !only_w0 || wid == 0; const int nvalid = only_w0 ? (wid == 0 ? nvalid_w0 : 0) : 32;
    bf16x8 qr[16];
    { const bf16* Qw = Q + (row0 + wid * 32 + r32) * 1024 + hcol + hi * 8;
#pragma unroll
      for (int d0 = 0; d0 < 16; ++d0) qr[d0] = active ? *(const bf16x8*)(Qw + d0 * 16) : (bf16x8){0, 0, 0, 0, 0, 0, 0, 0}; }
    LAS float* wsf = (LAS float*)(lds + L_WS) + wid * 64;
    f32x4 st[2][2];
#define XA_ISSUE(i) do { if (F32SRC) { _Pragma("unroll") for (int c2 = 0; c2 < 2; ++c2) { const float* s = src_of<float>((const float*)Kh_, (const float*)Vh_, pitch, (i), tid + 512 * c2); st[c2][0] = *(const f32x4*)s; st[c2][1] = *(const f32x4*)(s + 4); } } \
        else { _Pragma("unroll") for (int c2 = 0; c2 < 2; ++c2) fa::glds16(src_of<bf16>((const bf16*)Kh_, (const bf16*)Vh_, pitch, (i), (2 * wid + c2) * 64 + lane), (unsigned)__builtin_amdgcn_readfirstlane(lds0 + L_T + ((i) & 1) * TSZ + (2 * wid + c2) * 1024)); } } while (0)
#define XA_COMMIT(i) do { if (F32SRC) { _Pragma("unroll") for (int c2 = 0; c2 < 2; ++c2) *(LAS u32x4*)(lds + L_T + ((i) & 1) * TSZ + (tid + 512 * c2) * 16) = \
        (u32x4){pk2(st[c2][0][0], st[c2][0][1]), pk2(st[c2][0][2], st[c2][0][3]), pk2(st[c2][1][0], st[c2][1][1]), pk2(st[c2][1][2], st[c2][1][3])}; } } while (0)
    XA_ISSUE(0); XA_COMMIT(0);
    f32x16 S[8];
#pragma unroll
    for (int t = 0; t < 8; ++t) {
        XA_WAIT_BAR(); XA_ISSUE(t + 1);
        const LAS char* kp = lds + L_T + (t & 1) * TSZ + hi * 512 + r32 * 16;
        S[t] = f32x16{};
#pragma unroll
        for (int d0 = 0; d0 < 16; ++d0) S[t] = __builtin_amdgcn_mfma_f32_32x32x16_bf16(*(const LAS bf16x8*)(kp + d0 * 1024), qr[d0], S[t], 0, 0, 0);
        XA_COMMIT(t + 1);
    }
    float mx = S[0][0];
#pragma unroll
    for (int t = 0; t < 8; ++t)
#pragma unroll
        for (int r = 0; r < 16; ++r) mx = __builtin_fmaxf(mx, S[t][r]);
    { auto rr = __builtin_amdgcn_permlane32_swap(__float_as_uint(mx), __float_as_uint(mx), false, false); mx = __builtin_fmaxf(__uint_as_float(rr[0]), __uint_as_float(rr[1])); }
    float l = 0.f; u32x4 pw[16];
#pragma unroll
    for (int t = 0; t < 8; ++t) {
#pragma unroll
        for (int r = 0; r < 16; ++r) { S[t][r] = ex2(S[t][r] - mx); l += S[t][r]; }
        pw[2 * t] = (u32x4){pk2(S[t][0], S[t][1]), pk2(S[t][2], S[t][3]), pk2(S[t][4], S[t][5]), pk2(S[t][6], S[t][7])};
        pw[2 * t + 1] = (u32x4){pk2(S[t][8], S[t][9]), pk2(S[t][10], S[t][11]), pk2(S[t][12], S[t][13]), pk2(S[t][14], S[t][15])}; }
    { auto rr = __builtin_amdgcn_permlane32_swap(__float_as_uint(l), __float_as_uint(l), false, false); l = __uint_as_float(rr[0]) + __uint_as_float(rr[1]); }
    if (hi == 0) wsf[r32] = l;
    float rli[16];
#pragma unroll
    for (int r = 0; r < 16; ++r) rli[r] = __builtin_amdgcn_rcpf(wsf[fa::crow(r, hi)]);
    const int vbl = (int)(lds0 + L_T) + ((lane >> 4) & 1) * 32 + (lane & 3) * 8 + (4 * hi + ((lane & 15) >> 2)) * 64;
    LAS bf16* stg = (LAS bf16*)(lds + L_OST) + wid * 1024;
#pragma unroll
    for (int db = 0; db < 8; ++db) {
        XA_WAIT_BAR(); if (db < 7) XA_ISSUE(8 + db + 1);
        const int vb = vbl + (db & 1) * TSZ;
        f32x16 o = f32x16{};
#pragma unroll
        for (int k4 = 0; k4 < 4; ++k4) { s16x4 vlo[4], vhi[4];
#pragma unroll
            for (int kk = 0; kk < 4; ++kk) {
                asm volatile("ds_read_b64_tr_b16 %0,%1 offset:%c2" : "=&v"(vlo[kk]) : "v"(vb), "i"((k4 * 4 + kk) * 1024) : "memory");
                asm volatile("ds_read_b64_tr_b16 %0,%1 offset:%c2" : "=&v"(vhi[kk]) : "v"(vb), "i"((k4 * 4 + kk) * 1024 + 512) : "memory"); }
            asm volatile("s_waitcnt lgkmcnt(0)" ::: "memory"); __builtin_amdgcn_sched_barrier(0);
#pragma unroll
            for (int kk = 0; kk < 4; ++kk) o = __builtin_amdgcn_mfma_f32_32x32x16_bf16(__builtin_bit_cast(bf16x8, pw[k4 * 4 + kk]),
                (bf16x8){vlo[kk][0], vlo[kk][1], vlo[kk][2], vlo[kk][3], vhi[kk][0], vhi[kk][1], vhi[kk][2], vhi[kk][3]}, o, 0, 0, 0); }
        if (db < 7) XA_COMMIT(8 + db + 1);
#pragma unroll
        for (int r = 0; r < 16; ++r) stg[fa::crow(r, hi) * 32 + r32] = (bf16)(pk2(o[r] * rli[r], 0.f) & 0xffffu);
        LDS_WAIT();
#pragma unroll
        for (int ps = 0; ps < 2; ++ps) { const int row = ps * 16 + (lane >> 2), ch = lane & 3;
            const u32x4 v = *(const LAS u32x4*)(stg + row * 32 + ch * 8);
            if (row < nvalid) *(u32x4*)(O + (row0 + wid * 32 + row) * 1024 + hcol + 32 * db + ch * 8) = v; }
        LDS_WAIT();
    }
    asm volatile("s_waitcnt lgkmcnt(0)\n\ts_barrier" ::: "memory");
#undef XA_ISSUE
#undef XA_COMMIT
}
}

namespace ms {
constexpr int KSZ = 18432, L_T = 0, L_WS = 2 * KSZ, L_OST = L_WS + 8 * 64 * 4, L_BYTES = L_OST + 8 * 4096;
constexpr int PROW = 264;
#define MS_WAIT_BAR() asm volatile("s_waitcnt lgkmcnt(0)\n\ts_barrier" ::: "memory")
__device__ __forceinline__ const float* ms_ksrc(const float* ckvb, const float* krb, int key, int c) {
    const size_t o0 = (size_t)key * 256 + c * 8, o1 = (size_t)key * 32 + (c - 32) * 8; const bool lat = c < 32; return (lat ? ckvb : krb) + (lat ? o0 : o1); }
template <int NK> __device__ __forceinline__ void unit(const float* ckvb, const float* krb, int kclamp, const bf16* QA, float* P, LAS char* lds, unsigned lds0) {
    const int tid = pg8::pg8_tid(), lane = tid & 63, r32 = lane & 31, hi = lane >> 5; const int wid = __builtin_amdgcn_readfirstlane(tid >> 6);
    const bf16* Qw = QA + (size_t)(wid * 32 + r32) * 288 + hi * 8;
    f32x4 st[2][3][2];
#define MS_SRC(i, ci) (((i) < 8) ? ms_ksrc(ckvb, krb, min(32 * (i) + ((ci) & 31), kclamp), (ci) >> 5) \
                                  : ckvb + (size_t)min((ci) >> 2, kclamp) * 256 + 32 * ((i) - 8) + ((ci) & 3) * 8)
#define MS_NCH(i) (((i) < 8) ? 1152 : 1024)
#define MS_ISSUE(i, set) do { _Pragma("unroll") for (int c2 = 0; c2 < 3; ++c2) { const int ci = min(tid + 512 * c2, MS_NCH(i) - 1); const float* s = MS_SRC(i, ci); st[(set) & 1][c2][0] = *(const f32x4*)s; st[(set) & 1][c2][1] = *(const f32x4*)(s + 4); } } while (0)
#define MS_COMMIT(i, slot) do { _Pragma("unroll") for (int c2 = 0; c2 < 3; ++c2) { const int ci = min(tid + 512 * c2, MS_NCH(i) - 1); *(LAS u32x4*)(lds + L_T + ((slot) & 1) * KSZ + ci * 16) = \
        (u32x4){pk2(st[(slot) & 1][c2][0][0], st[(slot) & 1][c2][0][1]), pk2(st[(slot) & 1][c2][0][2], st[(slot) & 1][c2][0][3]), pk2(st[(slot) & 1][c2][1][0], st[(slot) & 1][c2][1][1]), pk2(st[(slot) & 1][c2][1][2], st[(slot) & 1][c2][1][3])}; } } while (0)
    constexpr int FIRSTV = 8;
#define MS_TILE(q) (((q) < NK) ? (q) : FIRSTV + (q) - NK)
    MS_ISSUE(MS_TILE(0), 0); MS_COMMIT(MS_TILE(0), 0); MS_ISSUE(MS_TILE(1), 1);
    f32x16 S[NK];
#pragma unroll
    for (int t = 0; t < NK; ++t) {
        MS_WAIT_BAR(); MS_ISSUE(MS_TILE(t + 2), t + 2);
        const LAS char* kp = lds + L_T + (t & 1) * KSZ + hi * 512 + r32 * 16;
        S[t] = f32x16{}; const bf16* Qt = Qw; asm volatile("" : "+v"(Qt));
#pragma unroll
        for (int d0 = 0; d0 < 18; ++d0) { S[t] = __builtin_amdgcn_mfma_f32_32x32x16_bf16(*(const LAS bf16x8*)(kp + d0 * 1024), *(const bf16x8*)(Qt + d0 * 16), S[t], 0, 0, 0);
            if (d0 % 6 == 5) __builtin_amdgcn_sched_barrier(0); }
        MS_COMMIT(MS_TILE(t + 1), t + 1);
    }
    constexpr int VS0 = (NK & 1);
    if (NK == 1) {
#pragma unroll
        for (int r = 8; r < 16; ++r) S[0][r] = -INFINITY; }
    float mx = S[0][0];
#pragma unroll
    for (int t = 0; t < NK; ++t)
#pragma unroll
        for (int r = 0; r < 16; ++r) mx = __builtin_fmaxf(mx, S[t][r]);
    { auto rr = __builtin_amdgcn_permlane32_swap(__float_as_uint(mx), __float_as_uint(mx), false, false); mx = __builtin_fmaxf(__uint_as_float(rr[0]), __uint_as_float(rr[1])); }
    float l = 0.f; u32x4 pw[2 * NK];
#pragma unroll
    for (int t = 0; t < NK; ++t) {
#pragma unroll
        for (int r = 0; r < 16; ++r) { S[t][r] = ex2(S[t][r] - mx); l += S[t][r]; }
        pw[2 * t] = (u32x4){pk2(S[t][0], S[t][1]), pk2(S[t][2], S[t][3]), pk2(S[t][4], S[t][5]), pk2(S[t][6], S[t][7])};
        pw[2 * t + 1] = (u32x4){pk2(S[t][8], S[t][9]), pk2(S[t][10], S[t][11]), pk2(S[t][12], S[t][13]), pk2(S[t][14], S[t][15])}; }
    { auto rr = __builtin_amdgcn_permlane32_swap(__float_as_uint(l), __float_as_uint(l), false, false); l = __uint_as_float(rr[0]) + __uint_as_float(rr[1]); }
    float* Pw = P + (size_t)(wid * 32) * PROW;
    if (hi == 0) { Pw[(size_t)r32 * PROW + 256] = mx; Pw[(size_t)r32 * PROW + 257] = l; }
    LAS float* stg = (LAS float*)(lds + L_OST) + wid * 1024;
#pragma unroll
    for (int db = 0; db < 8; ++db) {
        MS_WAIT_BAR(); if (db < 6) MS_ISSUE(FIRSTV + db + 2, NK + db + 2);
        const int vb = (int)(lds0 + L_T) + ((VS0 + db) & 1) * KSZ + ((lane >> 4) & 1) * 32 + (lane & 3) * 8 + (4 * hi + ((lane & 15) >> 2)) * 64;
        f32x16 o = f32x16{};
#pragma unroll
        for (int ks = 0; ks < 2 * NK; ++ks) { s16x4 vlo, vhi;
            asm volatile("ds_read_b64_tr_b16 %0,%1 offset:%c2" : "=&v"(vlo) : "v"(vb), "i"(ks * 1024) : "memory");
            asm volatile("ds_read_b64_tr_b16 %0,%1 offset:%c2" : "=&v"(vhi) : "v"(vb), "i"(ks * 1024 + 512) : "memory");
            asm volatile("s_waitcnt lgkmcnt(0)" ::: "memory"); __builtin_amdgcn_sched_barrier(0);
            o = __builtin_amdgcn_mfma_f32_32x32x16_bf16(__builtin_bit_cast(bf16x8, pw[ks]), (bf16x8){vlo[0], vlo[1], vlo[2], vlo[3], vhi[0], vhi[1], vhi[2], vhi[3]}, o, 0, 0, 0); }
#pragma unroll
        for (int r = 0; r < 16; ++r) stg[fa::crow(r, hi) * 32 + r32] = o[r];
        LDS_WAIT();
        { const int row = lane >> 1, cq = (lane & 1) * 16; float* dst = Pw + (size_t)row * PROW + 32 * db + cq;
#pragma unroll
          for (int k = 0; k < 4; ++k) *(f32x4*)(dst + 4 * k) = *(const LAS f32x4*)(stg + row * 32 + cq + 4 * k); }
        if (db < 7) MS_COMMIT(FIRSTV + db + 1, NK + db + 1);
        LDS_WAIT();
    }
    asm volatile("s_waitcnt lgkmcnt(0)\n\ts_barrier" ::: "memory");
#undef MS_SRC
#undef MS_ISSUE
#undef MS_COMMIT
#undef MS_NCH
#undef MS_TILE
}
}

constexpr int RING_OFF = 0, RING_BYTES = 131072;
constexpr int LDSCTL_OFF = RING_BYTES, MISC_OFF = LDSCTL_OFF + 320;
constexpr int LDS_BYTES = 147456;
constexpr int NWAVES = 8;
static_assert(fa::L_BYTES2 <= RING_BYTES && xa::L_BYTES <= RING_BYTES && ms::L_BYTES <= RING_BYTES, "attention LDS");

struct KArgs { const float* in[N_IN]; float* out; unsigned char* ws; int ph_lo, ph_hi; };
static_assert(sizeof(KArgs) == N_IN * 8 + 24, "KArgs has no padding");
typedef const __attribute__((address_space(4))) KArgs* KAP;
#define KA ((KAP)__builtin_amdgcn_kernarg_segment_ptr())

#define XB_TMO      128
#define XB_XCNT(j)  (256  + 64 * (j))
#define XB_XSUB(j)  (1280 + 64 * (j))
#define XB_XGEN(j)  (2304 + 64 * (j))
#define XB_TOP      3328
#define XB_TOPGEN   3392
#define XCD_BAR_WORDS 3456
#define XB_SPIN_CAP (1u << 18)

__device__ __forceinline__ unsigned xb_ld(unsigned* p)              { return __hip_atomic_load(p, __ATOMIC_RELAXED, __HIP_MEMORY_SCOPE_AGENT); }
__device__ __forceinline__ unsigned xb_add(unsigned* p, unsigned v) { return __hip_atomic_fetch_add(p, v, __ATOMIC_RELAXED, __HIP_MEMORY_SCOPE_AGENT); }
__device__ __forceinline__ unsigned xb_xcc_id() { return (unsigned)__builtin_amdgcn_s_getreg((3 << 11) | 20) & 0xFu; }
#define XB_SPIN(cond, bar) do { unsigned _sp = 0; while (cond) { __builtin_amdgcn_s_sleep(1); \
    if ((++_sp & 255u) == 0u) { if (xb_ld(&(bar)[XB_TMO])) break; if (_sp > XB_SPIN_CAP) { atomicAdd(&(bar)[XB_TMO], 1u); break; } } } } while (0)

struct XcdBarrier {
    unsigned* bar; unsigned x;
    volatile LAS unsigned* st;
};

__device__ __forceinline__ XcdBarrier xcd_barrier_post(unsigned* bar, volatile LAS unsigned* st) {
    XcdBarrier b; b.bar = bar; b.x = xb_xcc_id(); b.st = st;
    if (threadIdx.x == 0) (void)xb_add(&bar[XB_XCNT(b.x)], 1u);
    return b;
}
__device__ __forceinline__ void xcd_barrier_complete(unsigned* bar, unsigned x, unsigned& nloc, unsigned& nx) {
    const unsigned G = gridDim.x * gridDim.y * gridDim.z;
    unsigned sum, cnt, mine, sp = 0u;
    for (;;) {
        sum = 0u; cnt = 0u; mine = 0u;
#pragma unroll
        for (unsigned j = 0; j < 16; ++j) { const unsigned c = xb_ld(&bar[XB_XCNT(j)]); sum += c; cnt += (c > 0u) ? 1u : 0u; mine = (j == x) ? c : mine; }
        if (sum == G) break;
        __builtin_amdgcn_s_sleep(1);
        if ((++sp & 255u) == 0u) { if (xb_ld(&bar[XB_TMO])) break; if (sp > XB_SPIN_CAP) { atomicAdd(&bar[XB_TMO], 1u); break; } }
    }
    nloc = mine > 0u ? mine : 1u; nx = cnt > 0u ? cnt : 1u;
}

__device__ __forceinline__ void xcd_barrier(const XcdBarrier& b) {
    asm volatile("s_waitcnt vmcnt(0)" ::: "memory");
    __syncthreads();
    if (threadIdx.x == 0) {
        unsigned* bar = b.bar;
        __builtin_amdgcn_s_waitcnt(0);
        unsigned nloc = b.st[0], nx = b.st[1];
        if (nloc == 0u) { xcd_barrier_complete(bar, b.x, nloc, nx); b.st[0] = nloc; b.st[1] = nx; }
        const unsigned old = xb_add(&bar[XB_XSUB(b.x)], 1u);
        const unsigned gen = old / nloc;
        if (old + 1u == (gen + 1u) * nloc) {
            __builtin_amdgcn_fence(__ATOMIC_RELEASE, "agent");
            asm volatile("s_waitcnt vmcnt(0)" ::: "memory");
            const unsigned og = xb_add(&bar[XB_TOP], 1u);
            const unsigned tg = og / nx;
            if (og + 1u == (tg + 1u) * nx) xb_add(&bar[XB_TOPGEN], 1u);
            else XB_SPIN(xb_ld(&bar[XB_TOPGEN]) == tg, bar);
            __builtin_amdgcn_fence(__ATOMIC_ACQUIRE, "agent");
            xb_add(&bar[XB_XGEN(b.x)], 1u);
            asm volatile("s_waitcnt vmcnt(0)" ::: "memory");
        } else {
            XB_SPIN(xb_ld(&bar[XB_XGEN(b.x)]) == gen, bar);
            __builtin_amdgcn_fence(__ATOMIC_ACQUIRE, "agent");
            asm volatile("s_waitcnt vmcnt(0)" ::: "memory");
        }
    }
    __syncthreads();
}

struct Seg { const float* W; int ldw, c0, ncols, K; bf16* T; int ldt, r0; const float* g; };
__device__ __forceinline__ Seg get_seg(KAP a, unsigned char* ws, int idx) {
    Seg s; s.g = nullptr; s.r0 = 0; s.c0 = 0; s.ldw = 1024; s.ncols = 1024; s.K = 1024; s.ldt = 1024; s.W = nullptr; s.T = nullptr;
    if (idx < 4) { const int j = idx & 1; s.W = a->in[I_WFI] + (size_t)j * 1024 * 4112; s.ldw = 4112; s.T = (bf16*)(ws + WS_WFI) + (size_t)j * 4352 * 1024; s.g = a->in[I_GMIX] + (size_t)(2 * j) * 1024;
        if (idx < 2) { s.c0 = 0; s.ncols = 3072; s.r0 = 0; } else { s.c0 = 3088; s.ncols = 1024; s.r0 = 3072; } }
    else if (idx < 6) { const int j = idx - 4; s.W = a->in[I_WFO] + (size_t)j * 1024 * 1024; s.T = (bf16*)(ws + WS_WFO) + (size_t)j * 1024 * 1024; }
    else if (idx < 12) { const int e = idx - 6, j = e / 3, part = e % 3; s.W = a->in[I_WMA] + (size_t)j * 1024 * 672; s.ldw = 672; s.T = (bf16*)(ws + WS_WMA) + (size_t)j * 768 * 1024; s.g = a->in[I_GMIX] + (size_t)(2 * j + 1) * 1024;
        if (part == 0) { s.c0 = 384; s.ncols = 256; s.r0 = 0; } else if (part == 1) { s.c0 = 0; s.ncols = 384; s.r0 = 256; } else { s.c0 = 640; s.ncols = 32; s.r0 = 640; } }
    else if (idx < 14) { const int j = idx - 12; s.W = a->in[I_WMQB] + (size_t)j * 384 * 1536; s.ldw = 1536; s.ncols = 1536; s.K = 384; s.T = (bf16*)(ws + WS_WMQ) + (size_t)j * 1536 * 384; s.ldt = 384; s.g = a->in[I_GMQ] + (size_t)j * 384; }
    else if (idx < 18) { const int j = idx & 1; const bool raw = idx >= 16; s.W = a->in[I_WMKVB] + (size_t)j * 256 * 2048; s.ldw = 2048; s.ncols = 2048; s.K = 256; s.ldt = 256;
        s.T = (bf16*)(ws + (raw ? WS_WMKVR : WS_WMKV)) + (size_t)j * 2048 * 256; s.g = raw ? nullptr : a->in[I_GMKV] + (size_t)j * 256; }
    else if (idx < 20) { const int j = idx - 18; s.W = a->in[I_WMO] + (size_t)j * 1024 * 1024; s.T = (bf16*)(ws + WS_WMO) + (size_t)j * 1024 * 1024; }
    else if (idx < 24) { const int i = idx - 20; s.W = a->in[I_WXQ] + (size_t)i * 1024 * 1024; s.T = (bf16*)(ws + WS_WXQ) + (size_t)i * 1024 * 1024; s.g = a->in[I_GCROSS] + (size_t)i * 1024; }
    else if (idx < 28) { const int i = idx - 24; s.W = a->in[I_WXO] + (size_t)i * 1024 * 1024; s.T = (bf16*)(ws + WS_WXO) + (size_t)i * 1024 * 1024; }
    else if (idx < 32) { const int i = idx - 28; s.W = a->in[I_WXKV] + (size_t)i * 1024 * 2048; s.ldw = 2048; s.ncols = 2048; s.T = (bf16*)(ws + WS_WXKV) + (size_t)i * 2048 * 1024; s.g = a->in[I_GMEM] + (size_t)i * 1024; }
    else if (idx < 36) { const int i = idx - 32; s.W = a->in[I_WDN] + (size_t)i * 2816 * 1024; s.K = 2816; s.T = (bf16*)(ws + WS_WDN) + (size_t)i * 1024 * 2816; s.ldt = 2816; }
    else if (idx < 212) { const int e = idx - 36, i = e / 44, t = e % 44, pn = t >> 1, half = t & 1; s.W = a->in[I_WGU] + (size_t)i * 1024 * 5632; s.ldw = 5632; s.c0 = half * 2816 + 128 * pn; s.ncols = 128;
        s.T = (bf16*)(ws + WS_WGU) + (size_t)i * 5632 * 1024; s.r0 = 256 * pn + 128 * half; s.g = a->in[I_GFFN] + (size_t)i * 1024; }
    else { const int j = idx - 212; s.W = a->in[I_WFI] + (size_t)j * 1024 * 4112; s.ldw = 4112; s.c0 = 3072; s.ncols = 32; s.T = (bf16*)(ws + WS_WFI) + (size_t)j * 4352 * 1024; s.r0 = 4096; s.g = a->in[I_GMIX] + (size_t)(2 * j) * 1024; }
    return s;
}
constexpr int NSEG = 214;
__device__ __forceinline__ void tr_load(const Seg& s, int item, int lane, float (&v)[32]) {
    const int nnb = s.ncols / 32, kb = item / nnb, nb = item % nnb; const float* p = s.W + (size_t)(64 * kb + (lane >> 5)) * s.ldw + s.c0 + 32 * nb + (lane & 31);
#pragma unroll
    for (int i = 0; i < 32; ++i) v[i] = p[(size_t)(2 * i) * s.ldw];
}
__device__ __forceinline__ void tr_store(const Seg& s, int item, int lane, const float (&v)[32], LAS float* scr) {
    const int nnb = s.ncols / 32, kb = item / nnb, nb = item % nnb, k0 = 64 * kb, n0 = 32 * nb;
#pragma unroll
    for (int i = 0; i < 32; ++i) scr[(2 * i + (lane >> 5)) * 33 + (lane & 31)] = v[i];
    LDS_WAIT(); asm volatile("" ::: "memory");
    const int c = lane & 7; f32x4 g0 = (f32x4){1.f, 1.f, 1.f, 1.f}, g1 = g0;
    if (s.g) { g0 = *(const f32x4*)(s.g + k0 + 8 * c); g1 = *(const f32x4*)(s.g + k0 + 8 * c + 4); }
#pragma unroll
    for (int j = 0; j < 4; ++j) { const int n = (lane >> 3) + 8 * j; const LAS float* p = scr + (8 * c) * 33 + n;
        u32x4 o; o.x = pk2(p[0 * 33] * g0[0], p[1 * 33] * g0[1]); o.y = pk2(p[2 * 33] * g0[2], p[3 * 33] * g0[3]); o.z = pk2(p[4 * 33] * g1[0], p[5 * 33] * g1[1]); o.w = pk2(p[6 * 33] * g1[2], p[7 * 33] * g1[3]);
        *(u32x4*)(s.T + (size_t)(s.r0 + n0 + n) * s.ldt + k0 + 8 * c) = o; }
    LDS_WAIT(); asm volatile("" ::: "memory");
}
__device__ __forceinline__ void cvt_blocks(const float* src, bf16* dst, int nblk, int blk, size_t dstride, int gtid, int nthr) {
    const long total = (long)nblk * blk / 8;
    for (long v = gtid; v < total; v += nthr) { const long e = v * 8; const int b = (int)(e / blk), o = (int)(e % blk);
        const f32x4 x = *(const f32x4*)(src + e), y = *(const f32x4*)(src + e + 4);
        *(u32x4*)(dst + (size_t)b * dstride + o) = (u32x4){pk2(x[0], x[1]), pk2(x[2], x[3]), pk2(y[0], y[1]), pk2(y[2], y[3])}; }
}
__device__ __forceinline__ void p0_prologue(KAP a, LAS unsigned char* lds, int gw, int NGW, int wave, int lane, int pmask) {
    unsigned char* ws = a->ws; const int gtid = gw * 64 + lane, nthr = NGW * 64;
    LAS float* scr = (LAS float*)(lds + RING_OFF + wave * 16384);
#undef P0_PARTS
#define P0_PARTS pmask
    if (P0_PARTS & 1) {
        int total = 0;
        for (int sg = 0; sg < NSEG; ++sg) { const Seg s = get_seg(a, ws, sg); total += (s.K / 64) * (s.ncols / 32); }
        int sg = 0, base = 0; Seg sc = get_seg(a, ws, 0); int nit = (sc.K / 64) * (sc.ncols / 32);
#define P0_ADVANCE(gi) while ((gi) >= base + nit) { base += nit; ++sg; sc = get_seg(a, ws, sg); nit = (sc.K / 64) * (sc.ncols / 32); }
        float va[32], vb[32]; Seg sa = sc, sb = sc; int ia = 0, ib = 0;
        int gi = gw;
        if (gi < total) { P0_ADVANCE(gi); sa = sc; ia = gi - base; tr_load(sa, ia, lane, va); }
        while (gi < total) {
            int gn = gi + NGW;
            if (gn < total) { P0_ADVANCE(gn); sb = sc; ib = gn - base; tr_load(sb, ib, lane, vb); }
            tr_store(sa, ia, lane, va, scr);
            gi = gn; if (gi >= total) break;
            gn = gi + NGW;
            if (gn < total) { P0_ADVANCE(gn); sa = sc; ia = gn - base; tr_load(sa, ia, lane, va); }
            tr_store(sb, ib, lane, vb, scr);
            gi = gn;
        }
#undef P0_ADVANCE
    }
    if (P0_PARTS & 2) {
    cvt_blocks(a->in[I_WMKVB], (bf16*)(ws + WS_WKN), 1, 2 * 256 * 2048, 0, gtid, nthr); }
    if (P0_PARTS & 4) { const u32x4 z = (u32x4){0u, 0u, 0u, 0u};
      for (int v = gtid; v < 2 * 224 * 128; v += nthr) { const int j = v / (224 * 128), r = v % (224 * 128); *(u32x4*)((bf16*)(ws + WS_WFI) + ((size_t)j * 4352 + 4128) * 1024 + (size_t)r * 8) = z; }
      for (int v = gtid; v < 2 * 96 * 128; v += nthr) { const int j = v / (96 * 128), r = v % (96 * 128); *(u32x4*)((bf16*)(ws + WS_WMA) + ((size_t)j * 768 + 672) * 1024 + (size_t)r * 8) = z; }
    }
    if (P0_PARTS & 16) for (int v = gtid; v < 4096 * 16; v += nthr) { const int pos = v >> 4, c = v & 15; const double inv = pow(10000.0, -(double)c / 16.0), ang = (double)pos * inv;
        ((float*)(ws + WS_ROPC))[v] = (float)cos(ang); ((float*)(ws + WS_ROPS))[v] = (float)sin(ang); }
    if (P0_PARTS & 32) for (int row = gw; row < MT; row += NGW) { const float* xr = (row < MP) ? a->in[I_XP] + (size_t)row * 1024 : a->in[I_XS] + (size_t)(row - MP) * 1024;
        float sq = 0.f; bf16* o = (bf16*)(ws + WS_XB) + (size_t)row * 1024;
#pragma unroll
        for (int j = 0; j < 4; ++j) { const f32x4 v = *(const f32x4*)(xr + 256 * j + 4 * lane); sq += pg8::dot4(v); *(u32x2*)(o + 256 * j + 4 * lane) = pg8::pk4(v); }
        sq = wave_sum(sq);
        if (lane < 16) ((float*)(ws + WS_SSQ))[(size_t)row * 16 + lane] = (lane == 0) ? sq : 0.f; }
    if (P0_PARTS & 64) for (int row = gw; row < 2048; row += NGW) { const float* xr = a->in[I_MEM] + (size_t)row * 1024; f32x4 v[4]; float sq = 0.f;
#pragma unroll
        for (int j = 0; j < 4; ++j) { v[j] = *(const f32x4*)(xr + 256 * j + 4 * lane); sq += pg8::dot4(v[j]); }
        const float r = rsqrtf(wave_sum(sq) * (1.0f / 1024.0f) + EPS); bf16* o = (bf16*)(ws + WS_MB) + (size_t)row * 1024;
#pragma unroll
        for (int j = 0; j < 4; ++j) *(u32x2*)(o + 256 * j + 4 * lane) = pg8::pk4(v[j] * r); }
}

__device__ __forceinline__ float ssq_rstd16(const float* ssq, int row) {
    const f32x4 a = *(const f32x4*)(ssq + (size_t)row * 16), b = *(const f32x4*)(ssq + (size_t)row * 16 + 4), c = *(const f32x4*)(ssq + (size_t)row * 16 + 8), d = *(const f32x4*)(ssq + (size_t)row * 16 + 12);
    const float s = ((a[0] + a[1]) + (a[2] + a[3])) + ((b[0] + b[1]) + (b[2] + b[3])) + ((c[0] + c[1]) + (c[2] + c[3])) + ((d[0] + d[1]) + (d[2] + d[3]));
    return rsqrtf(s * (1.0f / 1024.0f) + EPS);
}
__device__ __forceinline__ void cum_local_prompt(KAP a, int bh, LAS float* red, int wave, int lane) {
    unsigned char* ws = a->ws; const float* lfr = (const float*)(ws + WS_LFR); const int b = bh >> 4, h = bh & 15; float* cb = (float*)(ws + WS_CB) + (size_t)bh * 4096;
    float v[8];
#pragma unroll
    for (int k = 0; k < 8; ++k) v[k] = lfr[((size_t)b * 4096 + 512 * wave + 64 * k + lane) * 16 + h];
    float carry = 0.f;
#pragma unroll
    for (int k = 0; k < 8; ++k) {
#pragma unroll
        for (int o = 1; o < 64; o <<= 1) { const float y = __shfl_up(v[k], o); if (lane >= o) v[k] += y; }
        v[k] += carry; carry = __shfl(v[k], 63); }
    if (lane == 0) red[wave] = carry;
    __syncthreads();
    float off = 0.f;
#pragma unroll
    for (int w = 0; w < 7; ++w) off += (w < wave) ? red[w] : 0.f;
#pragma unroll
    for (int k = 0; k < 8; ++k) cb[512 * wave + 64 * k + lane] = -(v[k] + off) * LOG2E;
    VM_WAIT(); __syncthreads();
}
__device__ __forceinline__ void cum_local_sample(KAP a, int L, int pair, LAS float* red, int wave, int lane) {
    unsigned char* ws = a->ws; const float* lfr = (const float*)(ws + WS_LFR); const int bs = pair >> 4, h = pair & 15;
    const float* lfc = a->in[I_CFL] + (size_t)L * 32 * 2048 * 16; float* cb = (float*)(ws + WS_CBS) + (size_t)pair * 2080;
    float x[4], v[4];
#pragma unroll
    for (int k = 0; k < 4; ++k) x[k] = lfc[((size_t)bs * 2048 + 256 * wave + 64 * k + lane) * 16 + h];
    float carry = 0.f;
#pragma unroll
    for (int k = 3; k >= 0; --k) { float t = x[k];
#pragma unroll
        for (int o = 1; o < 64; o <<= 1) { const float y = __shfl_down(t, o); if (lane + o < 64) t += y; }
        v[k] = carry + t - x[k]; carry += __shfl(t, 0); }
    if (lane == 0) red[wave] = carry;
    __syncthreads();
    float off = 0.f;
#pragma unroll
    for (int w = 1; w < 8; ++w) off += (w > wave) ? red[w] : 0.f;
#pragma unroll
    for (int k = 0; k < 4; ++k) cb[256 * wave + 64 * k + lane] = (v[k] + off) * LOG2E;
    if (wave == 0) { float t = (lane < 16) ? lfr[((size_t)MP + bs * 16 + lane) * 16 + h] : 0.f;
#pragma unroll
        for (int o = 1; o < 16; o <<= 1) { const float y = __shfl_up(t, o); if (lane >= o) t += y; }
        if (lane < 32) cb[2048 + lane] = (lane < 16) ? -t * LOG2E : 0.f; }
    VM_WAIT(); __syncthreads();
}
__device__ __forceinline__ void ckv_fixup(KAP a, int L, int gw, int NGW, int lane) {
    unsigned char* ws = a->ws; const f32x4 g = *(const f32x4*)(a->in[I_GMKV] + (size_t)L * 256 + 4 * lane);
    for (int row = gw; row < MT; row += NGW) { const f32x4 s4 = *(const f32x4*)((const float*)(ws + WS_SSQKV) + (size_t)row * 4);
        const float r = rsqrtf(((s4[0] + s4[1]) + (s4[2] + s4[3])) * (1.0f / 256.0f) + EPS);
        const f32x4 v = *(const f32x4*)((const float*)(ws + WS_CKVU) + (size_t)row * 256 + 4 * lane) * r * g;
        if (row < MP) *(f32x4*)(a->out + O_MCP + ((size_t)L * MP + row) * 256 + 4 * lane) = v;
        else { const int rs = row - MP, bs = rs >> 4, t = rs & 15; *(f32x4*)(a->out + O_MCS + ((size_t)L * MS + rs) * 256 + 4 * lane) = v;
            (void)bs; (void)t; } }
}
__device__ __forceinline__ void final_phase(KAP a, int gw, int NGW, int lane) {
    for (int row = gw; row < MT; row += NGW) { const float r = ssq_rstd16((const float*)(a->ws + WS_SSQ), row); float* y = a->out + (size_t)row * 1024; const bf16* x = (const bf16*)(a->ws + WS_XB) + (size_t)row * 1024;
#pragma unroll
        for (int j = 0; j < 4; ++j) { const f32x4 g = *(const f32x4*)(a->in[I_GFINAL] + 256 * j + 4 * lane); const u32x2 w = *(const u32x2*)(x + 256 * j + 4 * lane);
            const f32x4 xv = (f32x4){__builtin_bit_cast(float, w.x << 16), __builtin_bit_cast(float, w.x & 0xffff0000u), __builtin_bit_cast(float, w.y << 16), __builtin_bit_cast(float, w.y & 0xffff0000u)};
            *(f32x4*)(y + 256 * j + 4 * lane) = xv * r * g; } }
}

__device__ __forceinline__ void foxs_item(KAP a, int L, int it, LAS unsigned char* lds, int wid, int lane) {
    unsigned char* ws = a->ws; const int pair = it * 2 + (wid >> 2), b = pair >> 4, h = pair & 15, sp = wid & 3, g = lane >> 4, li = lane & 15;
    const float* ck = a->in[I_CFK] + (size_t)L * 32 * 2048 * 1024 + ((size_t)b * 2048 * 16 + h) * 64;
    const float* cv = a->in[I_CFV] + (size_t)L * 32 * 2048 * 1024 + ((size_t)b * 2048 * 16 + h) * 64;
    const float* cbs = (const float*)(ws + WS_CBS) + (size_t)pair * 2080;
    const bf16* QF = (const bf16*)(ws + WS_QF); const bf16* KF = (const bf16*)(ws + WS_KF); const bf16* VF = (const bf16*)(ws + WS_VF);
    const size_t srow = (size_t)MP + b * 16;
    bf16x8 qf[2];
#pragma unroll
    for (int d0 = 0; d0 < 2; ++d0) qf[d0] = *(const bf16x8*)(QF + (srow + li) * 1024 + h * 64 + 32 * d0 + 8 * g);
    float m = -1e30f, l = 0.f; f32x4 o[4];
#pragma unroll
    for (int db = 0; db < 4; ++db) o[db] = (f32x4){0.f, 0.f, 0.f, 0.f};
    const int kv0 = 512 * sp;
    auto kl = [&](int s, int blk, int d0) -> bf16x8 { const float* p = ck + (size_t)(kv0 + 32 * s + 16 * blk + li) * 1024 + 32 * d0 + 8 * g; return a16::cvt8(*(const f32x4*)p, *(const f32x4*)(p + 4)); };
    auto vl = [&](int s, int db) -> bf16x8 { const float* p = cv + (size_t)(kv0 + 32 * s + 4 * g) * 1024 + 16 * db + li;
        const f32x4 x = (f32x4){p[0], p[1024], p[2048], p[3072]}, y = (f32x4){p[16 * 1024], p[17 * 1024], p[18 * 1024], p[19 * 1024]}; return a16::cvt8(x, y); };
    auto sf = [&](int s, f32x4& sA, f32x4& sB) { const float* p = cbs + kv0 + 32 * s + 4 * g; sA += *(const f32x4*)p; sB += *(const f32x4*)(p + 16); };
    a16::steps<2, 4>(0, 16, qf, kl, vl, sf, m, l, o, lane);
    if (sp == 3) {
        auto kl2 = [&](int, int blk, int d0) -> bf16x8 { bf16x8 z = {0, 0, 0, 0, 0, 0, 0, 0}; if (blk == 0) z = *(const bf16x8*)(KF + (srow + li) * 1024 + h * 64 + 32 * d0 + 8 * g); return z; };
        auto vl2 = [&](int, int db) -> bf16x8 { const bf16* p = VF + (srow + 4 * g) * 1024 + h * 64 + 16 * db + li;
            const u32x4 w = (u32x4){(unsigned)p[0] | ((unsigned)p[1024] << 16), (unsigned)p[2048] | ((unsigned)p[3072] << 16), 0u, 0u}; return __builtin_bit_cast(bf16x8, w); };
        auto sf2 = [&](int, f32x4& sA, f32x4& sB) { const f32x4 bb = *(const f32x4*)(cbs + 2048 + 4 * g);
#pragma unroll
            for (int r = 0; r < 4; ++r) { sA[r] = (4 * g + r > li) ? -INFINITY : sA[r] + bb[r]; sB[r] = -INFINITY; } };
        a16::steps<2, 4>(0, 1, qf, kl2, vl2, sf2, m, l, o, lane);
    }
    LAS float* PO = (LAS float*)(lds + RING_OFF) + wid * 1024; LAS float* PM = (LAS float*)(lds + RING_OFF + 32768) + wid * 32;
#pragma unroll
    for (int db = 0; db < 4; ++db)
#pragma unroll
        for (int r = 0; r < 4; ++r) PO[(4 * g + r) * 64 + 16 * db + li] = o[db][r];
    if (g == 0) { PM[li] = m; PM[16 + li] = l; }
    __syncthreads();
    {
        const int w0 = (wid >> 2) * 4, db = wid & 3; const bf16* GF = (const bf16*)(ws + WS_GF); bf16* OF = (bf16*)(ws + WS_OM);
#pragma unroll
        for (int r = 0; r < 4; ++r) { const int q = 4 * g + r; float mm = -1e30f;
#pragma unroll
            for (int s2 = 0; s2 < 4; ++s2) mm = __builtin_fmaxf(mm, ((LAS float*)(lds + RING_OFF + 32768) + (w0 + s2) * 32)[q]);
            float num = 0.f, den = 0.f;
#pragma unroll
            for (int s2 = 0; s2 < 4; ++s2) { LAS float* pm = (LAS float*)(lds + RING_OFF + 32768) + (w0 + s2) * 32; const float wgt = ex2(pm[q] - mm);
                num += wgt * ((LAS float*)(lds + RING_OFF) + (w0 + s2) * 1024)[q * 64 + 16 * db + li]; den += wgt * pm[16 + q]; }
            const size_t idx = (srow + q) * 1024 + h * 64 + 16 * db + li;
            OF[idx] = (bf16)(pk2(num / den * bf2f(GF[idx]), 0.f) & 0xffffu); }
    }
    __syncthreads();
}
__device__ __forceinline__ void mlas_item(KAP a, int L, int it, LAS unsigned char* lds, unsigned lds0, int wid, int lane) {
    unsigned char* ws = a->ws; const int b = (it < 256) ? (it >> 3) : (it - 256), c = (it < 256) ? (it & 7) : 8, g = lane >> 4, li = lane & 15;
    const bf16* QM = (const bf16*)(ws + WS_QM); const bf16* WKN = (const bf16*)(ws + WS_WKN) + (size_t)L * 256 * 2048;
    bf16* QA = (bf16*)(ws + WS_QA) + (size_t)it * 256 * 288;
#ifndef DBG_QP_REP
#define DBG_QP_REP 1
#endif
    for (int rep = 0; rep < DBG_QP_REP; ++rep)
    for (int hh = 0; hh < 2; ++hh) { const int h = 2 * wid + hh; const bf16* qrow = QM + ((size_t)MP + b * 16 + li) * 1536 + h * 96; bf16* qa = QA + (size_t)(wid * 32 + hh * 16) * 288;
        const bf16x8 qn0 = *(const bf16x8*)(qrow + 8 * g), qn1 = *(const bf16x8*)(qrow + 32 + 8 * g);
#pragma unroll
        for (int cb = 0; cb < 16; ++cb) { const bf16* wp = WKN + (size_t)(16 * cb + li) * 2048 + h * 128 + 8 * g;
            f32x4 acc = a16::mfma16(qn0, *(const bf16x8*)wp, (f32x4){0.f, 0.f, 0.f, 0.f}); acc = a16::mfma16(qn1, *(const bf16x8*)(wp + 32), acc);
#pragma unroll
            for (int r = 0; r < 4; ++r) qa[(size_t)(4 * g + r) * 288 + 16 * cb + li] = (bf16)(pk2(acc[r], 0.f) & 0xffffu); }
        *(bf16x8*)(qa + (size_t)li * 288 + 256 + 8 * g) = *(const bf16x8*)(qrow + 64 + 8 * g); }
    VM_WAIT();
    float* P = (float*)(ws + WS_PART) + ((size_t)(b * 9 + c) * 256) * ms::PROW;
    if (c < 8) { const size_t jb = (size_t)L * 32 + b;
        ms::unit<8>(a->in[I_CCKV] + (jb * 2048 + 256 * c) * 256, a->in[I_CKR] + (jb * 2048 + 256 * c) * 32, 255, QA, P, (LAS char*)(lds + RING_OFF), lds0 + RING_OFF);
    } else { const size_t ro = (size_t)L * MS + b * 16;
        ms::unit<1>(a->out + O_MCS + ro * 256, a->out + O_MRS + ro * 32, 15, QA, P, (LAS char*)(lds + RING_OFF), lds0 + RING_OFF); }
}
__device__ __forceinline__ void mlas_combine(KAP a, int L, LAS unsigned char* lds, int gw, int NGW, int wid, int lane) {
    unsigned char* ws = a->ws; LAS bf16* scr = (LAS bf16*)(lds + RING_OFF + wid * 8192);
    const bf16* WV = (const bf16*)(ws + WS_WMKVR) + (size_t)L * 2048 * 256; bf16* OM = (bf16*)(ws + WS_OM); const int g = lane >> 4, li = lane & 15;
    for (int e = gw; e < 512; e += NGW) { const int b = e >> 4, h = e & 15; const int q = lane >> 2, cg = (lane & 3) * 64;
        const float* P0 = (const float*)(ws + WS_PART) + ((size_t)(b * 9) * 256 + (h >> 1) * 32 + (h & 1) * 16 + q) * ms::PROW; constexpr size_t CS = (size_t)256 * ms::PROW;
        float mm = -1e30f;
#pragma unroll
        for (int c = 0; c < 9; ++c) mm = __builtin_fmaxf(mm, P0[c * CS + 256]);
        float wgt[9], den = 0.f;
#pragma unroll
        for (int c = 0; c < 9; ++c) { wgt[c] = ex2(P0[c * CS + 256] - mm); den += wgt[c] * P0[c * CS + 257]; }
        const float id = 1.0f / den;
        for (int j = 0; j < 64; j += 4) { f32x4 acc = (f32x4){0.f, 0.f, 0.f, 0.f};
#pragma unroll
            for (int c = 0; c < 9; ++c) acc += *(const f32x4*)(P0 + c * CS + cg + j) * wgt[c];
            *(LAS u32x2*)(scr + q * 256 + cg + j) = pg8::pk4(acc * id); }
        LDS_WAIT();
        bf16x8 af[8];
#pragma unroll
        for (int d0 = 0; d0 < 8; ++d0) af[d0] = *(const LAS bf16x8*)(scr + li * 256 + 32 * d0 + 8 * g);
#pragma unroll
        for (int db = 0; db < 4; ++db) { f32x4 acc = (f32x4){0.f, 0.f, 0.f, 0.f}; const bf16* wp = WV + (size_t)(h * 128 + 64 + 16 * db + li) * 256 + 8 * g;
#pragma unroll
            for (int d0 = 0; d0 < 8; ++d0) acc = a16::mfma16(af[d0], *(const bf16x8*)(wp + 32 * d0), acc);
            bf16* O = OM + ((size_t)MP + b * 16 + 4 * g) * 1024 + h * 64 + 16 * db + li; const unsigned w0 = pk2(acc[0], acc[1]), w1 = pk2(acc[2], acc[3]);
            O[0] = (bf16)(w0 & 0xffffu); O[1024] = (bf16)(w0 >> 16); O[2048] = (bf16)(w1 & 0xffffu); O[3072] = (bf16)(w1 >> 16); }
        LDS_WAIT();
    }
}
typedef float f32x2v_t __attribute__((ext_vector_type(2)));
template <int K, class F> __device__ __forceinline__ void thin_tiles(const bf16* A, const bf16* Bt, LAS unsigned char* lds, int vcu, int G, int wave, int lane, F epi) {
    const int g = lane >> 4, li = lane & 15; constexpr int nks = K / 256;
    LAS float* part = (LAS float*)(lds + RING_OFF);
#pragma unroll 1
    for (int tt = vcu; tt < 512; tt += G) { const int rb = tt & 31, cg = tt >> 5;
        const bf16* ap = A + (size_t)(MP + 16 * rb + li) * K + wave * (K / 8) + 8 * g; const bf16* bp = Bt + (size_t)(64 * cg + li) * K + wave * (K / 8) + 8 * g;
        f32x4 acc[4];
#pragma unroll
        for (int nb = 0; nb < 4; ++nb) acc[nb] = (f32x4){0.f, 0.f, 0.f, 0.f};
#pragma unroll
        for (int s0 = 0; s0 < nks; s0 += 4) { bf16x8 a[4], b[4][4]; const bf16x8 z = {0, 0, 0, 0, 0, 0, 0, 0};
#pragma unroll
            for (int u = 0; u < 4; ++u) { const bool on = s0 + u < nks; a[u] = on ? *(const bf16x8*)(ap + 32 * (s0 + u)) : z;
#pragma unroll
                for (int nb = 0; nb < 4; ++nb) b[u][nb] = on ? *(const bf16x8*)(bp + (size_t)nb * 16 * K + 32 * (s0 + u)) : z; }
#pragma unroll
            for (int u = 0; u < 4; ++u)
#pragma unroll
                for (int nb = 0; nb < 4; ++nb) acc[nb] = a16::mfma16(a[u], b[u][nb], acc[nb]); }
#pragma unroll
        for (int nb = 0; nb < 4; ++nb)
#pragma unroll
            for (int r = 0; r < 4; ++r) part[wave * 1024 + (4 * g + r) * 64 + 16 * nb + li] = acc[nb][r];
        __syncthreads();
        const int e = (2 * wave + (lane >> 5)) * 64 + 2 * (lane & 31); float s0v = 0.f, s1v = 0.f;
#pragma unroll
        for (int w = 0; w < 8; ++w) { const f32x2v_t v = *(const LAS f32x2v_t*)(part + w * 1024 + e); s0v += v[0]; s1v += v[1]; }
        epi(MP + 16 * rb + 2 * wave + (lane >> 5), 64 * cg + 2 * (lane & 31), cg, s0v, s1v);
        __syncthreads(); }
}
template <int K> __device__ __forceinline__ void thin_resid(KAP a, const bf16* A, const bf16* Bt, int first, LAS unsigned char* lds, int vcu, int G, int wave, int lane) {
    unsigned char* ws = a->ws; const float* xs = a->in[I_XS] - (size_t)MP * 1024; bf16* XB = (bf16*)(ws + WS_XB); float* SSQ = (float*)(ws + WS_SSQ);
    thin_tiles<K>(A, Bt, lds, vcu, G, wave, lane, [&](int row, int col, int cg, float v0, float v1) {
        const size_t o = (size_t)row * 1024 + col; float x0, x1;
        if (first) { const f32x2v_t xo = *(const f32x2v_t*)(xs + o); x0 = xo[0]; x1 = xo[1]; } else { const unsigned w = *(const unsigned*)(XB + o); x0 = __builtin_bit_cast(float, w << 16); x1 = __builtin_bit_cast(float, w & 0xffff0000u); }
        x0 += v0; x1 += v1; *(unsigned*)(XB + o) = pk2(x0, x1);
        float sq = x0 * x0 + x1 * x1; sq += __shfl_xor(sq, 1); sq += __shfl_xor(sq, 2); sq += __shfl_xor(sq, 4); sq += __shfl_xor(sq, 8); sq += __shfl_xor(sq, 16);
        if ((lane & 31) == 0) SSQ[(size_t)row * 16 + cg] = sq; });
}
__device__ __forceinline__ void thin_xq(KAP a, const bf16* Bt, LAS unsigned char* lds, int vcu, int G, int wave, int lane) {
    unsigned char* ws = a->ws; const bf16* XB = (const bf16*)(ws + WS_XB); bf16* QX = (bf16*)(ws + WS_QX); const float* SSQ = (const float*)(ws + WS_SSQ);
    thin_tiles<1024>(XB, Bt, lds, vcu, G, wave, lane, [&](int row, int col, int, float v0, float v1) {
        const float rs = ssq_rstd16(SSQ, row) * C2_X; *(unsigned*)(QX + (size_t)row * 1024 + col) = pk2(v0 * rs, v1 * rs); });
}

constexpr int NPH = 41;
struct Ctx { int lane, wave, G, bx, vcu, gw, NGW; };
__device__ __forceinline__ Ctx mk_ctx() { Ctx c; const int tid = pg8::pg8_tid(); c.lane = tid & 63; c.wave = __builtin_amdgcn_readfirstlane(tid >> 6); int G_ = gridDim.x, bx_ = blockIdx.x; asm volatile("" : "+s"(G_), "+s"(bx_)); c.G = G_; c.bx = bx_;
    c.vcu = (c.G % 8 == 0) ? (c.bx % 8) * (c.G / 8) + c.bx / 8 : c.bx; c.gw = c.vcu * NWAVES + c.wave; c.NGW = c.G * NWAVES; return c; }
#define RSX(ws) pg8::RowScale{(const float*)((ws) + WS_SSQ), 16, 4, 1.0f / 1024.0f}
#define PHASE __device__ __noinline__ void
#define FATPH __device__ __forceinline__ void
__device__ __forceinline__ unsigned char* ws_ptr() { GAS unsigned char* w = (GAS unsigned char*)KA->ws; asm volatile("" : "+s"(w)); return (unsigned char*)w; }
#define WSB(off) ((const bf16*)(ws_ptr() + (off)))
__device__ __forceinline__ const float* in_ptr(int i) { GAS const float* w = (GAS const float*)KA->in[i]; asm volatile("" : "+s"(w)); return (const float*)w; }
__device__ __forceinline__ float* out_ptr() { GAS float* w = (GAS float*)KA->out; asm volatile("" : "+s"(w)); return (float*)w; }

FATPH ph_prologue(KAP a, LAS unsigned char* lds, int pmask) { const Ctx c = mk_ctx(); p0_prologue(a, lds, c.gw, c.NGW, c.wave, c.lane, pmask); __syncthreads(); }
FATPH ph_memkv(LAS unsigned char* lds) { const Ctx c = mk_ctx(); unsigned char* ws = ws_ptr(); float* out = out_ptr();
    pg8::Gemm g{WSB(WS_MB), WSB(WS_WXKV), 2048, 8192, 1024}; pg8::StaticOrder S; S.init(2048, 8192, c.G, c.bx);
    pg8::EpiMemKV E{out + O_MKP, out + O_MVP, (bf16*)(ws + WS_MKB), (bf16*)(ws + WS_MVB)};
    pg8::gemm_phase<pg8::EpiMemKV, pg8::StaticOrder, true, true>(lds + RING_OFF, g, S, E); }
FATPH ph_fox_in(LAS unsigned char* lds, int L) { const Ctx c = mk_ctx(); unsigned char* ws = ws_ptr(); float* out = out_ptr();
    pg8::Gemm g{WSB(WS_XB), WSB(WS_WFI) + (size_t)L * 4352 * 1024, MT, 4352, 1024}; pg8::StaticOrder S; S.init(MT, 4352, c.G, c.bx);
    pg8::EpiFoxIn E{RSX(ws), ws, out, in_ptr(I_BFF) + L * 16, L};
    pg8::gemm_phase<pg8::EpiFoxIn, pg8::StaticOrder, true, true>(lds + RING_OFF, g, S, E); }
FATPH ph_fox_sample(KAP a, LAS unsigned char* lds, int L) { const Ctx c = mk_ctx(); LAS float* red = (LAS float*)(lds + RING_OFF + 65536);
    for (int it = c.vcu; it < 256; it += c.G) { cum_local_sample(a, L, 2 * it, red, c.wave, c.lane); cum_local_sample(a, L, 2 * it + 1, red, c.wave, c.lane); foxs_item(a, L, it, lds, c.wave, c.lane); } }
__device__ __forceinline__ void unit2_of(int e, int& bh, int& qb) { bh = e >> 3; const int k = e & 7, s = (k >> 2) & 1, ii = k & 3, j = 2 * s + (ii >> 1); qb = (ii & 1) ? 7 - j : j; }
__device__ __forceinline__ void unit_of(int e, int& bh, int& qb) { bh = e >> 4; const int k = e & 15, s = (k >> 3) & 1, ii = k & 7, j = 2 * (ii >> 1) + s; qb = (ii & 1) ? 15 - j : j; }
FATPH ph_fox_attn(LAS unsigned char* lds, unsigned lds0) { const Ctx c = mk_ctx(); unsigned char* ws = ws_ptr();
    for (int e0 = c.vcu * 4; e0 < 1024; e0 += c.G * 4) {
        __syncthreads(); cum_local_prompt(KA, e0 >> 3, (LAS float*)(lds + RING_OFF + 65536), c.wave, c.lane);
        for (int i = 0; i < 4; ++i) { int bh, qb; unit2_of(e0 + i, bh, qb); const int b = bh >> 4, h = bh & 15;
            fa::Args A{WSB(WS_QF), 1024, h * 64, WSB(WS_KF), 1024, h * 64, nullptr, WSB(WS_VF), 1024, h * 64, (bf16*)(ws + WS_OM), h * 64,
                       WSB(WS_GF), (const float*)(ws + WS_CB) + (size_t)bh * 4096};
            fa::unit2<0>(A, (long)b * 4096, qb, (LAS char*)(lds + RING_OFF), lds0 + RING_OFF); } } }
FATPH ph_resid(LAS unsigned char* lds, const bf16* A, const bf16* Bt, int K, int first, int dummy = 0) { const Ctx c = mk_ctx(); unsigned char* ws = ws_ptr();
    pg8::Gemm g{A, Bt, MP, 1024, K}; pg8::StaticOrder S; S.init(MP, 1024, c.G, c.bx);
    pg8::EpiResid E{KA->in[I_XP], KA->in[I_XS], first, dummy ? (bf16*)(ws + WS_R1 + (size_t)MT * 4096) : (bf16*)(ws + WS_XB), dummy ? (float*)(ws + WS_R1 + (size_t)MT * 6144) : (float*)(ws + WS_SSQ)};
    pg8::gemm_phase<pg8::EpiResid, pg8::StaticOrder, true, true>(lds + RING_OFF, g, S, E); }
FATPH ph_scale_gemm(LAS unsigned char* lds, const bf16* A, const bf16* Bt, int M, int N, int K, const float* ssq, int stride, int ngrp, float inv_n, bf16* O, float scale) { const Ctx c = mk_ctx();
    pg8::Gemm g{A, Bt, M, N, K}; pg8::StaticOrder S; S.init(M, N, c.G, c.bx);
    pg8::EpiScaleBf16 E{pg8::RowScale{ssq, stride, ngrp, inv_n}, O, N, scale};
    pg8::gemm_phase<pg8::EpiScaleBf16, pg8::StaticOrder, true, true>(lds + RING_OFF, g, S, E); }
FATPH ph_cross(LAS unsigned char* lds, unsigned lds0, int layer) { const Ctx c = mk_ctx(); unsigned char* ws = ws_ptr();
    const bf16* QX = WSB(WS_QX); bf16* OX = (bf16*)(ws + WS_OM);
    const bool bal = (c.G == 256); const int nu = bal ? (c.vcu < 128 ? 1 : 3) : 2, ub = bal ? (c.vcu < 128 ? c.vcu : 128 + 3 * (c.vcu - 128)) : c.vcu * 2;
    for (int u0 = ub; u0 < 512; u0 += (bal ? 512 : c.G * 2))
        for (int i = 0; i < nu; ++i) { const int u = u0 + i, bh = u >> 4, qb = u & 15, b = bh >> 2, h = bh & 3; const size_t ko = ((size_t)layer * 2048 + b * 256) * 1024 + h * 256;
            xa::unit<false>(WSB(WS_MKB) + ko, WSB(WS_MVB) + ko, 1024, QX, OX, (size_t)b * 4096 + qb * 256, h * 256, 32, false, (LAS char*)(lds + RING_OFF), lds0 + RING_OFF); }
    for (int e = c.vcu; e < 128; e += c.G) { const int bs = e >> 2, h = e & 3; const size_t ko = ((size_t)(layer * 32 + bs) * 256) * 1024 + h * 256;
        xa::unit<true>(in_ptr(I_CMK) + ko, in_ptr(I_CMV) + ko, 1024, QX, OX, (size_t)MP + bs * 16, h * 256, 16, true, (LAS char*)(lds + RING_OFF), lds0 + RING_OFF); } }
FATPH ph_gu(LAS unsigned char* lds, int layer) { const Ctx c = mk_ctx(); unsigned char* ws = ws_ptr();
    pg8::Gemm g{WSB(WS_XB), WSB(WS_WGU) + (size_t)layer * 5632 * 1024, MT, 5632, 1024}; pg8::StaticOrder S; S.init(MT, 5632, c.G, c.bx);
    pg8::EpiSwiglu E{RSX(ws), (bf16*)(ws + WS_HB)}; pg8::gemm_phase<pg8::EpiSwiglu, pg8::StaticOrder, true, true>(lds + RING_OFF, g, S, E); }
FATPH ph_mla_a(LAS unsigned char* lds, int L) { const Ctx c = mk_ctx(); unsigned char* ws = ws_ptr(); float* out = out_ptr();
    pg8::Gemm g{WSB(WS_XB), WSB(WS_WMA) + (size_t)L * 768 * 1024, MT, 768, 1024}; pg8::StaticOrder S; S.init(MT, 768, c.G, c.bx);
    pg8::EpiMlaA E{RSX(ws), (float*)(ws + WS_CKVU), (bf16*)(ws + WS_CKVUB), (float*)(ws + WS_SSQKV), (bf16*)(ws + WS_CQ), (float*)(ws + WS_SSQQ), (bf16*)(ws + WS_KRB),
                   out + O_MRP + (size_t)L * MP * 32, out + O_MRS + (size_t)L * MS * 32, (const float*)(ws + WS_ROPC), (const float*)(ws + WS_ROPS)};
    pg8::gemm_phase<pg8::EpiMlaA, pg8::StaticOrder, true, true>(lds + RING_OFF, g, S, E); }
PHASE ph_fixup(KAP a, int L) { const Ctx c = mk_ctx(); ckv_fixup(a, L, c.gw, c.NGW, c.lane); }
FATPH ph_mla_q(LAS unsigned char* lds, int L, int kq) { const Ctx c = mk_ctx(); unsigned char* ws = ws_ptr();
    pg8::Gemm g{WSB(WS_CQ), WSB(WS_WMQ) + (size_t)L * 1536 * 384, MT, 1536, kq}; pg8::StaticOrder S; S.init(MT, 1536, c.G, c.bx);
    pg8::EpiMlaQ E{pg8::RowScale{(const float*)(ws + WS_SSQQ), 8, 2, 1.0f / 384.0f}, (bf16*)(ws + WS_QM), (const float*)(ws + WS_ROPC), (const float*)(ws + WS_ROPS)};
    pg8::gemm_phase<pg8::EpiMlaQ, pg8::StaticOrder, true, false>(lds + RING_OFF, g, S, E); }
FATPH ph_mla_sample(LAS unsigned char* lds, unsigned lds0, int L) { const Ctx c = mk_ctx(); for (int it = c.vcu; it < 288; it += c.G) mlas_item(KA, L, it, lds, lds0, c.wave, c.lane); __syncthreads(); }
FATPH ph_mla_attn(LAS unsigned char* lds, unsigned lds0) { const Ctx c = mk_ctx(); unsigned char* ws = ws_ptr();
    for (int e0 = c.vcu * 4; e0 < 1024; e0 += c.G * 4)
        for (int i = 0; i < 4; ++i) { int bh, qb; unit2_of(e0 + i, bh, qb); const int b = bh >> 4, h = bh & 15;
            fa::Args A{WSB(WS_QM), 1536, h * 96, WSB(WS_KVM), 2048, h * 128, WSB(WS_KRB), WSB(WS_KVM), 2048, h * 128 + 64, (bf16*)(ws + WS_OM), h * 64,
                       nullptr, nullptr};
            fa::unit2<1>(A, (long)b * 4096, qb, (LAS char*)(lds + RING_OFF), lds0 + RING_OFF); } }
FATPH ph_mla_comb(LAS unsigned char* lds, int L) { const Ctx c = mk_ctx(); mlas_combine(KA, L, lds, c.gw, c.NGW, c.wave, c.lane); }
PHASE ph_thin_resid(KAP a, LAS unsigned char* lds, const bf16* A, const bf16* Bt, int K, int first) { const Ctx c = mk_ctx(); if (K == 1024) thin_resid<1024>(a, A, Bt, first, lds, c.vcu, c.G, c.wave, c.lane); else thin_resid<DFF>(a, A, Bt, first, lds, c.vcu, c.G, c.wave, c.lane); }
PHASE ph_thin_xq(KAP a, LAS unsigned char* lds, const bf16* Bt) { const Ctx c = mk_ctx(); thin_xq(a, Bt, lds, c.vcu, c.G, c.wave, c.lane); }
PHASE ph_final(KAP a) { const Ctx c = mk_ctx(); final_phase(a, c.gw, c.NGW, c.lane); }
PHASE ph_grid_bar(GAS unsigned* barw, unsigned x, volatile LAS unsigned* st) { XcdBarrier b; b.bar = (unsigned*)barw; b.x = x; b.st = st; xcd_barrier(b); }

__global__ void __launch_bounds__(NWAVES * 64, 2) fwd_kernel(KArgs args) {
    extern __shared__ __attribute__((aligned(16))) unsigned char lds_raw[];
    LAS unsigned char* lds = (LAS unsigned char*)lds_raw;
    volatile LAS unsigned* MISC = (volatile LAS unsigned*)(lds + MISC_OFF);
    const int tid = threadIdx.x;
    const unsigned lds0 = (unsigned)(uintptr_t)lds_raw;
    for (int u = tid; u < (LDS_BYTES - LDSCTL_OFF) / 4; u += NWAVES * 64) ((LAS unsigned*)(lds + LDSCTL_OFF))[u] = 0u;
    __syncthreads();
    const XcdBarrier bar = xcd_barrier_post((unsigned*)(args.ws + WS_CTL) + CW_BAR, MISC + 8);
    const int lo = args.ph_lo, hi = args.ph_hi;
#ifndef DBG_DOUBLE
#define DBG_DOUBLE 0
#endif
#ifndef DBG_P0_AGAIN
#define DBG_P0_AGAIN 0
#endif
#define REP(bit) for (int rep_ = 0; rep_ < ((DBG_DOUBLE & (bit)) ? 2 : 1); ++rep_)
#define IN(k) (lo <= (k) && (k) < hi)
#define SEAM(k) do { if (IN(k) && IN((k) + 1)) { REP(256) ph_grid_bar((GAS unsigned*)bar.bar, bar.x, bar.st); } } while (0)
    if (IN(0)) { ph_prologue(KA, lds, 0x7f); if (DBG_P0_AGAIN) ph_prologue(KA, lds, DBG_P0_AGAIN); }
    SEAM(0);
    if (IN(1)) ph_memkv(lds);
    SEAM(1);
    for (int L = 0; L < 2; ++L) {
        const int pb = 2 + 19 * L;
        if (IN(pb)) { REP(8) ph_fox_in(lds, L); }
        SEAM(pb);
        if (IN(pb + 2)) { REP(64) ph_fox_sample(KA, lds, L); REP(32) ph_fox_attn(lds, lds0); }
        SEAM(pb + 2);
        if (IN(pb + 3)) { ph_thin_resid(KA, lds, WSB(WS_OM), WSB(WS_WFO) + (size_t)L * 1024 * 1024, 1024, L == 0); if (DBG_DOUBLE & 512) ph_resid(lds, WSB(WS_OM), WSB(WS_WFO) + (size_t)L * 1024 * 1024, 1024, L == 0, 1); ph_resid(lds, WSB(WS_OM), WSB(WS_WFO) + (size_t)L * 1024 * 1024, 1024, L == 0); }
        SEAM(pb + 3);
        for (int sub = 0; sub < 2; ++sub) {
            const int layer = 2 * L + sub, cb = pb + 4 + 10 * sub;
            if (sub == 1) {
                if (IN(pb + 9)) ph_mla_a(lds, L);
                SEAM(pb + 9);
                if (IN(pb + 10)) { ph_fixup(KA, L); ph_mla_q(lds, L, 384);
                    ph_scale_gemm(lds, WSB(WS_CKVUB), WSB(WS_WMKV) + (size_t)L * 2048 * 256, MP, 2048, 256, (const float*)(ws_ptr() + WS_SSQKV), 4, 1, 1.0f / 256.0f, (bf16*)(ws_ptr() + WS_KVM), 1.0f); }
                SEAM(pb + 10);
                if (IN(pb + 11)) { REP(128) ph_mla_sample(lds, lds0, L); REP(32) ph_mla_attn(lds, lds0); }
                SEAM(pb + 11);
                if (IN(pb + 12)) REP(16) ph_mla_comb(lds, L);
                SEAM(pb + 12);
                if (IN(pb + 13)) { ph_thin_resid(KA, lds, WSB(WS_OM), WSB(WS_WMO) + (size_t)L * 1024 * 1024, 1024, 0); if (DBG_DOUBLE & 512) ph_resid(lds, WSB(WS_OM), WSB(WS_WMO) + (size_t)L * 1024 * 1024, 1024, 0, 1); ph_resid(lds, WSB(WS_OM), WSB(WS_WMO) + (size_t)L * 1024 * 1024, 1024, 0); }
                SEAM(pb + 13);
            }
            if (IN(cb)) { ph_thin_xq(KA, lds, WSB(WS_WXQ) + (size_t)layer * 1024 * 1024); ph_scale_gemm(lds, WSB(WS_XB), WSB(WS_WXQ) + (size_t)layer * 1024 * 1024, MP, 1024, 1024, (const float*)(ws_ptr() + WS_SSQ), 16, 4, 1.0f / 1024.0f, (bf16*)(ws_ptr() + WS_QX), C2_X); }
            SEAM(cb);
            if (IN(cb + 1)) REP(2) ph_cross(lds, lds0, layer);
            SEAM(cb + 1);
            if (IN(cb + 2)) { ph_thin_resid(KA, lds, WSB(WS_OM), WSB(WS_WXO) + (size_t)layer * 1024 * 1024, 1024, 0); if (DBG_DOUBLE & 512) ph_resid(lds, WSB(WS_OM), WSB(WS_WXO) + (size_t)layer * 1024 * 1024, 1024, 0, 1); ph_resid(lds, WSB(WS_OM), WSB(WS_WXO) + (size_t)layer * 1024 * 1024, 1024, 0); }
            SEAM(cb + 2);
            if (IN(cb + 3)) REP(8) ph_gu(lds, layer);
            SEAM(cb + 3);
            if (IN(cb + 4)) { ph_thin_resid(KA, lds, WSB(WS_HB), WSB(WS_WDN) + (size_t)layer * 1024 * 2816, DFF, 0); if (DBG_DOUBLE & 512) ph_resid(lds, WSB(WS_HB), WSB(WS_WDN) + (size_t)layer * 1024 * 2816, DFF, 0, 1); ph_resid(lds, WSB(WS_HB), WSB(WS_WDN) + (size_t)layer * 1024 * 2816, DFF, 0); }
            SEAM(cb + 4);
        }
    }
    if (IN(40)) ph_final(KA);
#undef IN
#undef SEAM
}

#ifndef DBG_PH_HI
#define DBG_PH_HI NPH
#endif
#ifndef MK_PER_PHASE
#define MK_PER_PHASE 0
#endif
extern "C" void kernel_launch(void* const* d_in, const int* in_sizes, int n_in, void* d_out, int out_size, void* d_ws, size_t ws_size, hipStream_t stream) {
    static int grid = 0;
    if (grid == 0) {
        if (n_in != N_IN || (size_t)out_size != O_END || ws_size < WS_END) { fprintf(stderr, "kernel_launch: unexpected shapes (n_in %d, out %d, ws %zu; need %d, %zu, %zu)\n", n_in, out_size, ws_size, (int)N_IN, (size_t)O_END, (size_t)WS_END); grid = -1; return; }
        int dev = 0, cus = 0, per_cu = 0;
        if (hipGetDevice(&dev) != hipSuccess || hipDeviceGetAttribute(&cus, hipDeviceAttributeMultiprocessorCount, dev) != hipSuccess) { grid = -1; return; }
        if (hipFuncSetAttribute((const void*)fwd_kernel, hipFuncAttributeMaxDynamicSharedMemorySize, LDS_BYTES) != hipSuccess) { fprintf(stderr, "kernel_launch: hipFuncSetAttribute failed\n"); grid = -1; return; }
        if (hipOccupancyMaxActiveBlocksPerMultiprocessor(&per_cu, (const void*)fwd_kernel, NWAVES * 64, LDS_BYTES) != hipSuccess || per_cu < 1) { fprintf(stderr, "kernel_launch: occupancy query reports %d\n", per_cu); }
        (void)hipGetLastError();
        grid = cus;
    }
    if (grid < 0) return;
    if (hipMemsetAsync((char*)d_ws + WS_CTL, 0, CTL_ZERO_BYTES, stream) != hipSuccess) return;
    KArgs a{};
    for (int i = 0; i < N_IN; ++i) a.in[i] = (const float*)d_in[i];
    a.out = (float*)d_out; a.ws = (unsigned char*)d_ws;
#if MK_PER_PHASE
    for (int p = 0; p < NPH; ++p) { a.ph_lo = p; a.ph_hi = p + 1; hipLaunchKernelGGL(fwd_kernel, dim3(grid), dim3(NWAVES * 64), LDS_BYTES, stream, a); }
#else
    a.ph_lo = 0; a.ph_hi = DBG_PH_HI; hipLaunchKernelGGL(fwd_kernel, dim3(grid), dim3(NWAVES * 64), LDS_BYTES, stream, a);
#endif
}
```

Baseline: 7.711 ms.

## Store SwiGLU hidden in blocked tile layout and load it blocked in down-proj GEMM

The SwiGLU epilogue now writes the prompt rows of the hidden activation in a tile-blocked layout (BM rows x 64 columns contiguous), and the down-projection GEMM reads A with a new ABLK addressing mode that matches it, so each A tile is one contiguous block. The residual epilogue issues all bf16 loads of the previous residual before doing any arithmetic, and the MLA sample q-prime stage goes through LDS so the global writes are coalesced. Debug-only null-epilogue probes are added under flags. The blocked layout has to stay consistent with the thin residual path for the sample rows, which keep the row-major layout.

```diff
diff --git a/kernel.hip b/kernel.hip
--- a/kernel.hip
+++ b/kernel.hip
@@ -169,21 +169,17 @@
     const float* xin_p; const float* xin_s; int first; bf16_t* xb; float* ssq;
     __device__ __forceinline__ void operator()(const f32x4 (&acc)[2][2][4][2], const Unit& u, int wr, int wc, int, int) const { const int lane_ = pg8_tid() & 63, fr = lane_ & 15, fq = lane_ >> 4;
         const int col0 = u.pn * BM + wc * 32 + 8 * fq;
+        if (first) {
 #pragma unroll
         for (int ai = 0; ai < 2; ++ai) {
             f32x4 xo[4][2][2];
 #pragma unroll
             for (int m = 0; m < 4; ++m) { const int row = u.pm * BM + ai * HALF + wr * 64 + m * 16 + fr;
-                if (first) { const float* xi = (row < MP) ? xin_p + (size_t)row * 1024 : xin_s + (size_t)(row - MP) * 1024;
-#pragma unroll
-                    for (int bj = 0; bj < 2; ++bj)
-#pragma unroll
-                        for (int n = 0; n < 2; ++n) xo[m][bj][n] = *(const f32x4*)(xi + col0 + bj * HALF + n * 4);
-                } else {
-#pragma unroll
-                    for (int bj = 0; bj < 2; ++bj) { const u32x4 w = *(const u32x4*)(xb + (size_t)row * 1024 + col0 + bj * HALF);
-                        xo[m][bj][0] = (f32x4){__builtin_bit_cast(float, w.x << 16), __builtin_bit_cast(float, w.x & 0xffff0000u), __builtin_bit_cast(float, w.y << 16), __builtin_bit_cast(float, w.y & 0xffff0000u)};
-                        xo[m][bj][1] = (f32x4){__builtin_bit_cast(float, w.z << 16), __builtin_bit_cast(float, w.z & 0xffff0000u), __builtin_bit_cast(float, w.w << 16), __builtin_bit_cast(float, w.w & 0xffff0000u)}; } } }
+                const float* xi = (row < MP) ? xin_p + (size_t)row * 1024 : xin_s + (size_t)(row - MP) * 1024;
+#pragma unroll
+                for (int bj = 0; bj < 2; ++bj)
+#pragma unroll
+                    for (int n = 0; n < 2; ++n) xo[m][bj][n] = *(const f32x4*)(xi + col0 + bj * HALF + n * 4); }
 #pragma unroll
             for (int m = 0; m < 4; ++m) { const int row = u.pm * BM + ai * HALF + wr * 64 + m * 16 + fr; float sq = 0.f;
 #pragma unroll
@@ -193,6 +189,28 @@
                 sq += __shfl_xor(sq, 16); sq += __shfl_xor(sq, 32);
                 if (fq == 0) ssq[(size_t)row * 16 + u.pn * 4 + wc] = sq; }
             EPI_FENCE(); }
+        } else {
+            u32x4 raw[2][4][2];
+#pragma unroll
+            for (int ai = 0; ai < 2; ++ai)
+#pragma unroll
+                for (int m = 0; m < 4; ++m) { const int row = u.pm * BM + ai * HALF + wr * 64 + m * 16 + fr;
+#pragma unroll
+                    for (int bj = 0; bj < 2; ++bj) raw[ai][m][bj] = *(const u32x4*)(xb + (size_t)row * 1024 + col0 + bj * HALF); }
+            EPI_FENCE();
+#pragma unroll
+            for (int ai = 0; ai < 2; ++ai) {
+#pragma unroll
+                for (int m = 0; m < 4; ++m) { const int row = u.pm * BM + ai * HALF + wr * 64 + m * 16 + fr; float sq = 0.f;
+#pragma unroll
+                    for (int bj = 0; bj < 2; ++bj) { const int c = col0 + bj * HALF; const u32x4 w = raw[ai][m][bj];
+                        const f32x4 x0 = (f32x4){__builtin_bit_cast(float, w.x << 16), __builtin_bit_cast(float, w.x & 0xffff0000u), __builtin_bit_cast(float, w.y << 16), __builtin_bit_cast(float, w.y & 0xffff0000u)} + acc[ai][bj][m][0];
+                        const f32x4 x1 = (f32x4){__builtin_bit_cast(float, w.z << 16), __builtin_bit_cast(float, w.z & 0xffff0000u), __builtin_bit_cast(float, w.w << 16), __builtin_bit_cast(float, w.w & 0xffff0000u)} + acc[ai][bj][m][1];
+                        sq += dot4(x0) + dot4(x1);
+                        const u32x2 w0 = pk4(x0), w1 = pk4(x1); *(u32x4*)(xb + (size_t)row * 1024 + c) = (u32x4){w0.x, w0.y, w1.x, w1.y}; }
+                    sq += __shfl_xor(sq, 16); sq += __shfl_xor(sq, 32);
+                    if (fq == 0) ssq[(size_t)row * 16 + u.pn * 4 + wc] = sq; }
+                EPI_FENCE(); } }
     }
 };
 struct EpiScaleBf16 { static constexpr bool PERM = true, AFTER_DRAIN = false;
@@ -213,6 +231,8 @@
     RowScale rs; bf16_t* HB;
     __device__ __forceinline__ void operator()(const f32x4 (&acc)[2][2][4][2], const Unit& u, int wr, int wc, int, int) const { const int lane_ = pg8_tid() & 63, fr = lane_ & 15, fq = lane_ >> 4; float rsv[2][4]; rs.get8(u.pm * BM + wr * 64 + fr, fq, rsv);
         const int col0 = u.pn * HALF + wc * 32 + 8 * fq;
+        const bool blk = u.pm < MP / BM; const int rstr = blk ? 128 : DFF * 2;
+        const size_t hb0 = blk ? ((size_t)(u.pm * (DFF / 64) + (col0 >> 6)) * 32768 + (size_t)(col0 & 63) * 2) : ((size_t)u.pm * BM * DFF + col0) * 2;
 #pragma unroll
         for (int ai = 0; ai < 2; ++ai)
 #pragma unroll
@@ -222,7 +242,7 @@
 #pragma unroll
                     for (int i = 0; i < 4; ++i) h[i] = g[i] * sigm(g[i]) * uu[i];
                     const u32x2 hw = pk4(h); if (n == 0) { w.x = hw.x; w.y = hw.y; } else { w.z = hw.x; w.w = hw.y; } }
-                *(u32x4*)(HB + (size_t)row * DFF + col0) = w;
+                *(u32x4*)((char*)HB + hb0 + (size_t)(row - u.pm * BM) * rstr) = w;
                 if (m & 1) EPI_FENCE(); }
     }
 };
@@ -279,6 +299,17 @@
                 EPI_FENCE(); }
     }
 };
+struct EpiNull { static constexpr bool PERM = true, AFTER_DRAIN = false;
+    __device__ __forceinline__ void operator()(const f32x4 (&acc)[2][2][4][2], const Unit&, int, int, int, int) const {
+#pragma unroll
+        for (int ai = 0; ai < 2; ++ai)
+#pragma unroll
+            for (int bj = 0; bj < 2; ++bj)
+#pragma unroll
+                for (int m = 0; m < 4; ++m)
+#pragma unroll
+                    for (int n = 0; n < 2; ++n) asm volatile("" :: "v"(acc[ai][bj][m][n])); }
+};
 struct EpiMemKV { static constexpr bool PERM = false, AFTER_DRAIN = false;
     float* outk; float* outv; bf16_t* MKB; bf16_t* MVB;
     __device__ __forceinline__ void operator()(const f32x4 (&acc)[2][2][4][2], const Unit& u, int wr, int wc, int, int) const { const int lane_ = pg8_tid() & 63, fr = lane_ & 15, fq = lane_ >> 4;
@@ -296,17 +327,18 @@
     }
 };
 
-template <class Epi, class Sched, bool ALIGN_EPI = false, bool SP2 = false>
+template <class Epi, class Sched, bool ALIGN_EPI = false, bool SP2 = false, bool ABLK = false>
 __device__ __forceinline__ void gemm_phase(PG8_LAS unsigned char* lds, const Gemm g, const Sched& S, const Epi& E) {
     const int tid = pg8_tid(), wid = __builtin_amdgcn_readfirstlane(tid >> 6), lane = tid & 63, wr = wid >> 2, wc = wid & 3, fr = lane & 15, fq = lane >> 4;
     const int K = g.K, nt = K / BK;
     unsigned voffA[2], voffB[2];
 #pragma unroll
     for (int i = 0; i < 2; ++i) { int R, C; stage_rc(tid * 16 + i * 8192, R, C); const int Rb = Epi::PERM ? ((R & ~31) + perm32(R & 31)) : R;
-        voffA[i] = (unsigned)(R * K + C) * 2u; voffB[i] = (unsigned)(Rb * K + C) * 2u; }
+        voffA[i] = ABLK ? (unsigned)(R * BK + C) * 2u : (unsigned)(R * K + C) * 2u; voffB[i] = (unsigned)(Rb * K + C) * 2u; }
     const size_t kstep = (size_t)(BK * 2);
     const size_t hstep = (size_t)HALF * K * 2;
     const size_t tstep = 2 * hstep;
+    const size_t kstepA = ABLK ? (size_t)BM * BK * 2 : kstep, hstepA = ABLK ? (size_t)HALF * BK * 2 : hstep, tstepA = ABLK ? (size_t)nt * BM * BK * 2 : tstep;
     const unsigned ldsw = (unsigned)wid * 1024u;
     const int aoff = lds_byte(wr * 64 + fr, fq * 8), boff = lds_byte(wc * 32 + fr, fq * 8);
 #define PG8_SA(b, h) (((b) * 2 + (h)) * HTB)
@@ -333,41 +365,41 @@
 #pragma unroll
                 for (int n = 0; n < 2; ++n) acc[a][b][m][n] = (f32x4){0.f, 0.f, 0.f, 0.f};
     bf16x8 At[4][2], B0[2][2], B1[2][2];
-    const char* cA = (const char*)g.A + (size_t)cur.pm * tstep; const char* cB = (const char*)g.Bt + (size_t)cur.pn * tstep;
+    const char* cA = (const char*)g.A + (size_t)cur.pm * tstepA; const char* cB = (const char*)g.Bt + (size_t)cur.pn * tstep;
     S.a_ready(cur);
     if constexpr (SP2) {
-        PG8_STAGE(PG8_SB(0, 0), cB, voffB); PG8_STAGE(PG8_SB(0, 1), cB + hstep, voffB); PG8_STAGE(PG8_SA(0, 0), cA, voffA); PG8_STAGE(PG8_SA(0, 1), cA + hstep, voffA);
+        PG8_STAGE(PG8_SB(0, 0), cB, voffB); PG8_STAGE(PG8_SB(0, 1), cB + hstep, voffB); PG8_STAGE(PG8_SA(0, 0), cA, voffA); PG8_STAGE(PG8_SA(0, 1), cA + hstepA, voffA);
         if (wr == 1) PG8_BAR;
         PG8_WAIT_V(2); PG8_BAR;
-        PG8_STAGE(PG8_SB(1, 0), cB + kstep, voffB); PG8_STAGE(PG8_SA(1, 0), cA + kstep, voffA); PG8_STAGE(PG8_SB(1, 1), cB + hstep + kstep, voffB);
+        PG8_STAGE(PG8_SB(1, 0), cB + kstep, voffB); PG8_STAGE(PG8_SA(1, 0), cA + kstepA, voffA); PG8_STAGE(PG8_SB(1, 1), cB + hstep + kstep, voffB);
         PG8_WAIT_V(6); PG8_BAR;
     } else {
-        PG8_STAGE(PG8_SB(0, 0), cB, voffB); PG8_STAGE(PG8_SA(0, 0), cA, voffA); PG8_STAGE(PG8_SB(0, 1), cB + hstep, voffB); PG8_STAGE(PG8_SA(0, 1), cA + hstep, voffA);
+        PG8_STAGE(PG8_SB(0, 0), cB, voffB); PG8_STAGE(PG8_SA(0, 0), cA, voffA); PG8_STAGE(PG8_SB(0, 1), cB + hstep, voffB); PG8_STAGE(PG8_SA(0, 1), cA + hstepA, voffA);
         if (wr == 1) PG8_BAR;
         PG8_WAIT_V(4); PG8_BAR;
-        PG8_STAGE(PG8_SB(1, 0), cB + kstep, voffB); PG8_STAGE(PG8_SA(1, 0), cA + kstep, voffA); PG8_STAGE(PG8_SB(1, 1), cB + hstep + kstep, voffB);
+        PG8_STAGE(PG8_SB(1, 0), cB + kstep, voffB); PG8_STAGE(PG8_SA(1, 0), cA + kstepA, voffA); PG8_STAGE(PG8_SB(1, 1), cB + hstep + kstep, voffB);
         PG8_WAIT_V(6); PG8_BAR;
     }
     for (;;) {
         const bool has_next = S.next(ui + 1, nxt);
-        const char* nA = has_next ? (const char*)g.A + (size_t)nxt.pm * tstep : cA; const char* nB = has_next ? (const char*)g.Bt + (size_t)nxt.pn * tstep : cB;
+        const char* nA = has_next ? (const char*)g.A + (size_t)nxt.pm * tstepA : cA; const char* nB = has_next ? (const char*)g.Bt + (size_t)nxt.pn * tstep : cB;
         for (int t = 0; t < nt; t += 2) {
             const bool last = (t == nt - 2);
-            const char* a1 = cA + (size_t)(t + 1) * kstep;
-            const char* a2 = last ? nA : cA + (size_t)(t + 2) * kstep; const char* b2 = last ? nB : cB + (size_t)(t + 2) * kstep;
-            const char* a3 = a2 + kstep; const char* b3 = b2 + kstep;
+            const char* a1 = cA + (size_t)(t + 1) * kstepA;
+            const char* a2 = last ? nA : cA + (size_t)(t + 2) * kstepA; const char* b2 = last ? nB : cB + (size_t)(t + 2) * kstep;
+            const char* a3 = a2 + kstepA; const char* b3 = b2 + kstep;
             if (last && has_next) S.a_ready(nxt);
             if constexpr (SP2) {
-            PG8_LDB(B0, 0, 0); PG8_LDB(B1, 0, 1); PG8_SCHED; PG8_LDA(At, 0, 0); PG8_STAGE(PG8_SA(1, 1), a1 + hstep, voffA);
+            PG8_LDB(B0, 0, 0); PG8_LDB(B1, 0, 1); PG8_SCHED; PG8_LDA(At, 0, 0); PG8_STAGE(PG8_SA(1, 1), a1 + hstepA, voffA);
             PG8_WAIT_V(8); PG8_WAIT_L(0); PG8_BAR; PG8_MMA(0, 0, At, B0); PG8_MMA(0, 1, At, B1); PG8_BAR; PG8_SCHED;
             PG8_LDA(At, 0, 1); PG8_STAGE(PG8_SB(0, 0), b2, voffB); PG8_STAGE(PG8_SB(0, 1), b2 + hstep, voffB); PG8_STAGE(PG8_SA(0, 0), a2, voffA);
             PG8_WAIT_V(8); PG8_WAIT_L(0); PG8_BAR; PG8_MMA(1, 0, At, B0); PG8_MMA(1, 1, At, B1); PG8_BAR; PG8_SCHED;
-            PG8_LDB(B0, 1, 0); PG8_LDB(B1, 1, 1); PG8_SCHED; PG8_LDA(At, 1, 0); PG8_STAGE(PG8_SA(0, 1), a2 + hstep, voffA);
+            PG8_LDB(B0, 1, 0); PG8_LDB(B1, 1, 1); PG8_SCHED; PG8_LDA(At, 1, 0); PG8_STAGE(PG8_SA(0, 1), a2 + hstepA, voffA);
             PG8_WAIT_V(8); PG8_WAIT_L(0); PG8_BAR; PG8_MMA(0, 0, At, B0); PG8_MMA(0, 1, At, B1); PG8_BAR; PG8_SCHED;
             PG8_LDA(At, 1, 1); PG8_STAGE(PG8_SB(1, 0), b3, voffB); PG8_STAGE(PG8_SB(1, 1), b3 + hstep, voffB); PG8_STAGE(PG8_SA(1, 0), a3, voffA);
             PG8_WAIT_V(8); PG8_WAIT_L(0); PG8_BAR; PG8_MMA(1, 0, At, B0); PG8_MMA(1, 1, At, B1); PG8_BAR; PG8_SCHED;
             } else {
-            PG8_LDB(B0, 0, 0); PG8_SCHED; PG8_LDA(At, 0, 0); PG8_STAGE(PG8_SA(1, 1), a1 + hstep, voffA);
+            PG8_LDB(B0, 0, 0); PG8_SCHED; PG8_LDA(At, 0, 0); PG8_STAGE(PG8_SA(1, 1), a1 + hstepA, voffA);
             PG8_WAIT_L(8); PG8_BAR; PG8_WAIT_L(0); PG8_MMA(0, 0, At, B0); PG8_BAR; PG8_SCHED;
             PG8_LDB(B1, 0, 1); PG8_STAGE(PG8_SB(0, 0), b2, voffB);
             PG8_BAR; PG8_WAIT_L(0); PG8_MMA(0, 1, At, B1); PG8_BAR;
@@ -375,7 +407,7 @@
             PG8_BAR; PG8_WAIT_L(0); PG8_MMA(1, 0, At, B0); PG8_BAR; PG8_SCHED;
             PG8_STAGE(PG8_SB(0, 1), b2 + hstep, voffB);
             PG8_WAIT_V(6); PG8_BAR; PG8_MMA(1, 1, At, B1); PG8_BAR;
-            PG8_LDB(B0, 1, 0); PG8_SCHED; PG8_LDA(At, 1, 0); PG8_STAGE(PG8_SA(0, 1), a2 + hstep, voffA);
+            PG8_LDB(B0, 1, 0); PG8_SCHED; PG8_LDA(At, 1, 0); PG8_STAGE(PG8_SA(0, 1), a2 + hstepA, voffA);
             PG8_WAIT_L(8); PG8_BAR; PG8_WAIT_L(0); PG8_MMA(0, 0, At, B0); PG8_BAR; PG8_SCHED;
             PG8_LDB(B1, 1, 1); PG8_STAGE(PG8_SB(1, 0), b3, voffB);
             PG8_BAR; PG8_WAIT_L(0); PG8_MMA(0, 1, At, B1); PG8_BAR;
@@ -1184,23 +1216,27 @@
     }
     __syncthreads();
 }
-__device__ __forceinline__ void mlas_item(KAP a, int L, int it, LAS unsigned char* lds, unsigned lds0, int wid, int lane) {
+__device__ __forceinline__ void mlas_qprime(KAP a, int L, int it, LAS unsigned char* lds, int wid, int lane) {
     unsigned char* ws = a->ws; const int b = (it < 256) ? (it >> 3) : (it - 256), c = (it < 256) ? (it & 7) : 8, g = lane >> 4, li = lane & 15;
     const bf16* QM = (const bf16*)(ws + WS_QM); const bf16* WKN = (const bf16*)(ws + WS_WKN) + (size_t)L * 256 * 2048;
     bf16* QA = (bf16*)(ws + WS_QA) + (size_t)it * 256 * 288;
-#ifndef DBG_QP_REP
-#define DBG_QP_REP 1
-#endif
-    for (int rep = 0; rep < DBG_QP_REP; ++rep)
+    LAS bf16* scr = (LAS bf16*)(lds + RING_OFF + wid * 9216);
     for (int hh = 0; hh < 2; ++hh) { const int h = 2 * wid + hh; const bf16* qrow = QM + ((size_t)MP + b * 16 + li) * 1536 + h * 96; bf16* qa = QA + (size_t)(wid * 32 + hh * 16) * 288;
         const bf16x8 qn0 = *(const bf16x8*)(qrow + 8 * g), qn1 = *(const bf16x8*)(qrow + 32 + 8 * g);
 #pragma unroll
         for (int cb = 0; cb < 16; ++cb) { const bf16* wp = WKN + (size_t)(16 * cb + li) * 2048 + h * 128 + 8 * g;
             f32x4 acc = a16::mfma16(qn0, *(const bf16x8*)wp, (f32x4){0.f, 0.f, 0.f, 0.f}); acc = a16::mfma16(qn1, *(const bf16x8*)(wp + 32), acc);
 #pragma unroll
-            for (int r = 0; r < 4; ++r) qa[(size_t)(4 * g + r) * 288 + 16 * cb + li] = (bf16)(pk2(acc[r], 0.f) & 0xffffu); }
-        *(bf16x8*)(qa + (size_t)li * 288 + 256 + 8 * g) = *(const bf16x8*)(qrow + 64 + 8 * g); }
-    VM_WAIT();
+            for (int r = 0; r < 4; ++r) scr[(4 * g + r) * 288 + 16 * cb + li] = (bf16)(pk2(acc[r], 0.f) & 0xffffu); }
+        *(LAS bf16x8*)(scr + li * 288 + 256 + 8 * g) = *(const bf16x8*)(qrow + 64 + 8 * g);
+        LDS_WAIT();
+#pragma unroll
+        for (int j = 0; j < 9; ++j) *(u32x4*)(qa + (size_t)(lane + 64 * j) * 8) = *(const LAS u32x4*)(scr + (lane + 64 * j) * 8);
+        LDS_WAIT(); }
+    VM_WAIT(); __syncthreads();
+}
+__device__ __forceinline__ void mlas_attn(KAP a, int L, int it, LAS unsigned char* lds, unsigned lds0) {
+    unsigned char* ws = a->ws; const int b = (it < 256) ? (it >> 3) : (it - 256), c = (it < 256) ? (it & 7) : 8; const bf16* QA = (const bf16*)(ws + WS_QA) + (size_t)it * 256 * 288;
     float* P = (float*)(ws + WS_PART) + ((size_t)(b * 9 + c) * 256) * ms::PROW;
     if (c < 8) { const size_t jb = (size_t)L * 32 + b;
         ms::unit<8>(a->in[I_CCKV] + (jb * 2048 + 256 * c) * 256, a->in[I_CKR] + (jb * 2048 + 256 * c) * 32, 255, QA, P, (LAS char*)(lds + RING_OFF), lds0 + RING_OFF);
@@ -1314,10 +1350,11 @@
             fa::Args A{WSB(WS_QF), 1024, h * 64, WSB(WS_KF), 1024, h * 64, nullptr, WSB(WS_VF), 1024, h * 64, (bf16*)(ws + WS_OM), h * 64,
                        WSB(WS_GF), (const float*)(ws + WS_CB) + (size_t)bh * 4096};
             fa::unit2<0>(A, (long)b * 4096, qb, (LAS char*)(lds + RING_OFF), lds0 + RING_OFF); } } }
+template <bool ABLK = false>
 FATPH ph_resid(LAS unsigned char* lds, const bf16* A, const bf16* Bt, int K, int first, int dummy = 0) { const Ctx c = mk_ctx(); unsigned char* ws = ws_ptr();
     pg8::Gemm g{A, Bt, MP, 1024, K}; pg8::StaticOrder S; S.init(MP, 1024, c.G, c.bx);
     pg8::EpiResid E{KA->in[I_XP], KA->in[I_XS], first, dummy ? (bf16*)(ws + WS_R1 + (size_t)MT * 4096) : (bf16*)(ws + WS_XB), dummy ? (float*)(ws + WS_R1 + (size_t)MT * 6144) : (float*)(ws + WS_SSQ)};
-    pg8::gemm_phase<pg8::EpiResid, pg8::StaticOrder, true, true>(lds + RING_OFF, g, S, E); }
+    pg8::gemm_phase<pg8::EpiResid, pg8::StaticOrder, true, true, ABLK>(lds + RING_OFF, g, S, E); }
 FATPH ph_scale_gemm(LAS unsigned char* lds, const bf16* A, const bf16* Bt, int M, int N, int K, const float* ssq, int stride, int ngrp, float inv_n, bf16* O, float scale) { const Ctx c = mk_ctx();
     pg8::Gemm g{A, Bt, M, N, K}; pg8::StaticOrder S; S.init(M, N, c.G, c.bx);
     pg8::EpiScaleBf16 E{pg8::RowScale{ssq, stride, ngrp, inv_n}, O, N, scale};
@@ -1333,6 +1370,9 @@
 FATPH ph_gu(LAS unsigned char* lds, int layer) { const Ctx c = mk_ctx(); unsigned char* ws = ws_ptr();
     pg8::Gemm g{WSB(WS_XB), WSB(WS_WGU) + (size_t)layer * 5632 * 1024, MT, 5632, 1024}; pg8::StaticOrder S; S.init(MT, 5632, c.G, c.bx);
     pg8::EpiSwiglu E{RSX(ws), (bf16*)(ws + WS_HB)}; pg8::gemm_phase<pg8::EpiSwiglu, pg8::StaticOrder, true, true>(lds + RING_OFF, g, S, E); }
+FATPH ph_gu_null(LAS unsigned char* lds, int layer) { const Ctx c = mk_ctx();
+    pg8::Gemm g{WSB(WS_XB), WSB(WS_WGU) + (size_t)layer * 5632 * 1024, MT, 5632, 1024}; pg8::StaticOrder S; S.init(MT, 5632, c.G, c.bx);
+    pg8::EpiNull E{}; pg8::gemm_phase<pg8::EpiNull, pg8::StaticOrder, true, true>(lds + RING_OFF, g, S, E); }
 FATPH ph_mla_a(LAS unsigned char* lds, int L) { const Ctx c = mk_ctx(); unsigned char* ws = ws_ptr(); float* out = out_ptr();
     pg8::Gemm g{WSB(WS_XB), WSB(WS_WMA) + (size_t)L * 768 * 1024, MT, 768, 1024}; pg8::StaticOrder S; S.init(MT, 768, c.G, c.bx);
     pg8::EpiMlaA E{RSX(ws), (float*)(ws + WS_CKVU), (bf16*)(ws + WS_CKVUB), (float*)(ws + WS_SSQKV), (bf16*)(ws + WS_CQ), (float*)(ws + WS_SSQQ), (bf16*)(ws + WS_KRB),
@@ -1343,7 +1383,8 @@
     pg8::Gemm g{WSB(WS_CQ), WSB(WS_WMQ) + (size_t)L * 1536 * 384, MT, 1536, kq}; pg8::StaticOrder S; S.init(MT, 1536, c.G, c.bx);
     pg8::EpiMlaQ E{pg8::RowScale{(const float*)(ws + WS_SSQQ), 8, 2, 1.0f / 384.0f}, (bf16*)(ws + WS_QM), (const float*)(ws + WS_ROPC), (const float*)(ws + WS_ROPS)};
     pg8::gemm_phase<pg8::EpiMlaQ, pg8::StaticOrder, true, false>(lds + RING_OFF, g, S, E); }
-FATPH ph_mla_sample(LAS unsigned char* lds, unsigned lds0, int L) { const Ctx c = mk_ctx(); for (int it = c.vcu; it < 288; it += c.G) mlas_item(KA, L, it, lds, lds0, c.wave, c.lane); __syncthreads(); }
+PHASE ph_mla_qprime(KAP a, LAS unsigned char* lds, int L, int it) { const Ctx c = mk_ctx(); mlas_qprime(a, L, it, lds, c.wave, c.lane); }
+FATPH ph_mla_sample(LAS unsigned char* lds, unsigned lds0, int L) { const Ctx c = mk_ctx(); for (int it = c.vcu; it < 288; it += c.G) { ph_mla_qprime(KA, lds, L, it); mlas_attn(KA, L, it, lds, lds0); } __syncthreads(); }
 FATPH ph_mla_attn(LAS unsigned char* lds, unsigned lds0) { const Ctx c = mk_ctx(); unsigned char* ws = ws_ptr();
     for (int e0 = c.vcu * 4; e0 < 1024; e0 += c.G * 4)
         for (int i = 0; i < 4; ++i) { int bh, qb; unit2_of(e0 + i, bh, qb); const int b = bh >> 4, h = bh & 15;
@@ -1406,11 +1447,11 @@
             SEAM(cb);
             if (IN(cb + 1)) REP(2) ph_cross(lds, lds0, layer);
             SEAM(cb + 1);
-            if (IN(cb + 2)) { ph_thin_resid(KA, lds, WSB(WS_OM), WSB(WS_WXO) + (size_t)layer * 1024 * 1024, 1024, 0); if (DBG_DOUBLE & 512) ph_resid(lds, WSB(WS_OM), WSB(WS_WXO) + (size_t)layer * 1024 * 1024, 1024, 0, 1); ph_resid(lds, WSB(WS_OM), WSB(WS_WXO) + (size_t)layer * 1024 * 1024, 1024, 0); }
+            if (IN(cb + 2)) { ph_thin_resid(KA, lds, WSB(WS_OM), WSB(WS_WXO) + (size_t)layer * 1024 * 1024, 1024, 0); if (DBG_DOUBLE & 4096) ph_resid(lds, WSB(WS_OM), WSB(WS_WXO) + (size_t)layer * 1024 * 1024, 1024, 0, 1); ph_resid(lds, WSB(WS_OM), WSB(WS_WXO) + (size_t)layer * 1024 * 1024, 1024, 0); }
             SEAM(cb + 2);
-            if (IN(cb + 3)) REP(8) ph_gu(lds, layer);
+            if (IN(cb + 3)) { if (DBG_DOUBLE & 1024) ph_gu_null(lds, layer); REP(8) ph_gu(lds, layer); }
             SEAM(cb + 3);
-            if (IN(cb + 4)) { ph_thin_resid(KA, lds, WSB(WS_HB), WSB(WS_WDN) + (size_t)layer * 1024 * 2816, DFF, 0); if (DBG_DOUBLE & 512) ph_resid(lds, WSB(WS_HB), WSB(WS_WDN) + (size_t)layer * 1024 * 2816, DFF, 0, 1); ph_resid(lds, WSB(WS_HB), WSB(WS_WDN) + (size_t)layer * 1024 * 2816, DFF, 0); }
+            if (IN(cb + 4)) { ph_thin_resid(KA, lds, WSB(WS_HB), WSB(WS_WDN) + (size_t)layer * 1024 * 2816, DFF, 0); if (DBG_DOUBLE & 2048) ph_resid<true>(lds, WSB(WS_HB), WSB(WS_WDN) + (size_t)layer * 1024 * 2816, DFF, 0, 1); ph_resid<true>(lds, WSB(WS_HB), WSB(WS_WDN) + (size_t)layer * 1024 * 2816, DFF, 0); }
             SEAM(cb + 4);
         }
     }
```

After: 7.665 ms. No clear change (-0.6%).
